# Kernel tuning notes

Measured on AMD Instinct MI355X. Metric: run time of the kernel, lower is better.

Reference implementation:

```python
"""Bidirectional hybrid encoder block (1 layer): Griffin-style gated parallel merge of
(A) a centred short gated convolution mixer (LFM2/Hymba style) and
(B) bidirectional chunked gated linear attention (GLA) with a low-rank gated state,
both Mamba-style widened with a SiLU output gate, inside sandwich RMSNorm, with 16
Hymba-style learned meta tokens prepended to every sequence and dropped at the end.

Inputs:  x (BATCH, SEQ, D_MODEL) float32 plus per-layer parameters (leading DEPTH axis).
Output:  (BATCH, SEQ, D_MODEL).
"""
import jax, jax.numpy as jnp
from jax import lax
import numpy as np

D_MODEL = 1024
BATCH = 32
SEQ = 2048
DEPTH = 1

N_META = 16
D_CONV = D_MODEL
CONV_WIDTH = 3
GLA_HEADS = 4
DK = D_MODEL // 2
DV = D_MODEL
HEAD_K = DK // GLA_HEADS
HEAD_V = DV // GLA_HEADS
GATE_RANK = 16
GATE_NORMALIZER = 16.0
CHUNK = 64
EPS = 1e-6
IN_SPLITS = (D_CONV, D_CONV, D_CONV, D_CONV, DK, DK, DV, DV, GATE_RANK, GATE_RANK, D_MODEL, D_MODEL)
N_IN = sum(IN_SPLITS)


def rms_norm(x, g):
    xf = x.astype(jnp.float32)
    y = xf * lax.rsqrt(jnp.mean(xf * xf, axis=-1, keepdims=True) + EPS)
    return (y * g.astype(jnp.float32)).astype(x.dtype)


def short_conv_centred(u, w):
    half = CONV_WIDTH // 2
    L = u.shape[1]
    up = jnp.pad(u, ((0, 0), (half, half), (0, 0)))
    return sum(up[:, i:i + L] * w[i] for i in range(CONV_WIDTH))


def to_chunks(t, pad_front, pad_back, n_heads, head_dim):
    t = jnp.pad(t, ((0, 0), (pad_front, pad_back), (0, 0)))
    bn, lp, _ = t.shape
    t = t.reshape(bn, lp // CHUNK, CHUNK, n_heads, head_dim)
    return t.transpose(0, 3, 1, 2, 4)


def gla_chunked(q, k, v, g, strict):
    bn, nh, _, c, dk = q.shape
    dv = v.shape[-1]
    b = jnp.cumsum(g.astype(jnp.float32), axis=3)
    q_in = q * jnp.exp(b)
    k_in = k * jnp.exp(-b)
    scores = jnp.einsum('bhncd,bhnjd->bhncj', q_in, k_in)
    mask = jnp.tril(jnp.ones((c, c), dtype=bool), k=-1 if strict else 0)
    scores = jnp.where(mask, scores, 0.0)
    o_intra = jnp.einsum('bhncj,bhnje->bhnce', scores, v)
    b_last = b[..., -1:, :]
    k_dec = k * jnp.exp(b_last - b)
    decay = jnp.exp(b_last[..., 0, :])

    def step(state, xs):
        q_n, k_n, v_n, d_n = xs
        o_n = jnp.einsum('bhcd,bhde->bhce', q_n, state)
        state = state * d_n[..., None] + jnp.einsum('bhcd,bhce->bhde', k_n, v_n)
        return state, o_n

    xs = tuple(jnp.moveaxis(t, 2, 0) for t in (q_in, k_dec, v, decay))
    s0 = jnp.zeros((bn, nh, dk, dv), jnp.float32)
    _, o_inter = lax.scan(step, s0, xs)
    return o_intra + jnp.moveaxis(o_inter, 0, 2)


def hybrid_layer(h, g_pre, w_in, conv_w, w_gate_f, b_gate_f, w_gate_b, b_gate_b,
                 gla_g, w_out_c, w_out_g, w_out, g_post):
    bn, L, _ = h.shape
    pad_front = (-N_META) % CHUNK
    pad_back = (-(L - N_META)) % CHUNK
    u = rms_norm(h, g_pre)
    proj = jnp.einsum('bld,dn->bln', u, w_in)
    split_idx = np.cumsum(IN_SPLITS)[:-1].tolist()
    (c_b, c_c, c_x, c_z, q, k, v, r, lr_f, lr_b, m_a, m_b) = jnp.split(proj, split_idx, axis=-1)

    y_conv = c_b * short_conv_centred(c_c * c_x, conv_w) * jax.nn.silu(c_z)
    p_conv = jnp.einsum('blc,cd->bld', y_conv, w_out_c)

    g_f = jax.nn.log_sigmoid((lr_f @ w_gate_f + b_gate_f).astype(jnp.float32)) / GATE_NORMALIZER
    g_b = jax.nn.log_sigmoid((lr_b @ w_gate_b + b_gate_b).astype(jnp.float32)) / GATE_NORMALIZER
    qc = to_chunks(q * (HEAD_K ** -0.5), pad_front, pad_back, GLA_HEADS, HEAD_K)
    kc = to_chunks(k, pad_front, pad_back, GLA_HEADS, HEAD_K)
    vc = to_chunks(v, pad_front, pad_back, GLA_HEADS, HEAD_V)
    gfc = to_chunks(g_f, pad_front, pad_back, GLA_HEADS, HEAD_K)
    gbc = to_chunks(g_b, pad_front, pad_back, GLA_HEADS, HEAD_K)
    rev = lambda t: jnp.flip(t, axis=(2, 3))
    o_f = gla_chunked(qc, kc, vc, gfc, strict=False)
    o_b = rev(gla_chunked(rev(qc), rev(kc), rev(vc), rev(gbc), strict=True))
    o = (o_f + o_b).transpose(0, 2, 3, 1, 4).reshape(bn, -1, GLA_HEADS, HEAD_V)
    o = o[:, pad_front:pad_front + L]
    o = rms_norm(o, gla_g).reshape(bn, L, DV).astype(h.dtype)
    y_gla = o * jax.nn.silu(r)
    p_gla = jnp.einsum('blc,cd->bld', y_gla, w_out_g)

    merged = jax.nn.sigmoid(m_a) * p_conv + jax.nn.sigmoid(m_b) * p_gla
    out = jnp.einsum('bld,de->ble', merged, w_out)
    return h + rms_norm(out, g_post)


def setup_inputs(seed: int = 0) -> dict:
    key = jax.random.key(seed)
    ks = jax.random.split(key, 16)
    nrm = lambda k, shape, scale: jax.random.normal(k, shape, jnp.float32) * scale
    return {
        "x": nrm(ks[0], (BATCH, SEQ, D_MODEL), 1.0),
        "meta_tokens": nrm(ks[1], (N_META, D_MODEL), 1.0),
        "norm_pre": 1.0 + nrm(ks[2], (DEPTH, D_MODEL), 0.05),
        "w_in": nrm(ks[3], (DEPTH, D_MODEL, N_IN), D_MODEL ** -0.5),
        "conv_w": nrm(ks[4], (DEPTH, CONV_WIDTH, D_CONV), CONV_WIDTH ** -0.5),
        "w_gate_fwd": nrm(ks[5], (DEPTH, GATE_RANK, DK), GATE_RANK ** -0.5),
        "b_gate_fwd": nrm(ks[6], (DEPTH, DK), 0.1),
        "w_gate_bwd": nrm(ks[7], (DEPTH, GATE_RANK, DK), GATE_RANK ** -0.5),
        "b_gate_bwd": nrm(ks[8], (DEPTH, DK), 0.1),
        "gla_norm": 1.0 + nrm(ks[9], (DEPTH, HEAD_V), 0.05),
        "w_out_conv": nrm(ks[10], (DEPTH, D_CONV, D_MODEL), D_CONV ** -0.5),
        "w_out_gla": nrm(ks[11], (DEPTH, DV, D_MODEL), DV ** -0.5),
        "w_merge_out": nrm(ks[12], (DEPTH, D_MODEL, D_MODEL), D_MODEL ** -0.5),
        "norm_post": 1.0 + nrm(ks[13], (DEPTH, D_MODEL), 0.05),
    }


def reference(x, meta_tokens, norm_pre, w_in, conv_w, w_gate_fwd, b_gate_fwd, w_gate_bwd,
              b_gate_bwd, gla_norm, w_out_conv, w_out_gla, w_merge_out, norm_post):
    bn = x.shape[0]
    meta = jnp.broadcast_to(meta_tokens[None].astype(x.dtype), (bn, N_META, D_MODEL))
    h = jnp.concatenate([meta, x], axis=1)
    for l in range(DEPTH):
        h = hybrid_layer(h, norm_pre[l], w_in[l], conv_w[l], w_gate_fwd[l], b_gate_fwd[l],
                         w_gate_bwd[l], b_gate_bwd[l], gla_norm[l], w_out_conv[l],
                         w_out_gla[l], w_merge_out[l], norm_post[l])
    return h[:, N_META:]
```

## Files before the change

### kernel.hip

```cpp
#include <hip/hip_runtime.h>
#include <hip/hip_cooperative_groups.h>
#include <cstdio>
#include <cstdint>
namespace cg = cooperative_groups;

#define LAS __attribute__((address_space(3)))
typedef unsigned short bf16_t;
typedef short bf16x8 __attribute__((ext_vector_type(8)));
typedef short s16x4 __attribute__((ext_vector_type(4)));
typedef float f32x4 __attribute__((ext_vector_type(4)));
typedef float f32x2 __attribute__((ext_vector_type(2)));
typedef float f32x16 __attribute__((ext_vector_type(16)));
typedef unsigned u32x4 __attribute__((ext_vector_type(4)));
typedef unsigned u32x2 __attribute__((ext_vector_type(2)));
typedef __bf16 bf2_t __attribute__((ext_vector_type(2)));

__device__ __forceinline__ unsigned pk2(float lo, float hi) { f32x2 v = {lo, hi}; bf2_t b = __builtin_convertvector(v, bf2_t); return __builtin_bit_cast(unsigned, b); }
__device__ __forceinline__ float bflo(unsigned w) { return __builtin_bit_cast(float, w << 16); }
__device__ __forceinline__ float bfhi(unsigned w) { return __builtin_bit_cast(float, w & 0xffff0000u); }
__device__ __forceinline__ float sigm(float x) { return __builtin_amdgcn_rcpf(1.f + __expf(-x)); }
#define LDS_WAIT() asm volatile("s_waitcnt lgkmcnt(0)" ::: "memory")
#define LBAR() do { asm volatile("s_waitcnt lgkmcnt(0)" ::: "memory"); __builtin_amdgcn_s_barrier(); asm volatile("" ::: "memory"); } while (0)

typedef __amdgpu_buffer_rsrc_t rsrc_t;
typedef unsigned v4u_t __attribute__((__vector_size__(16)));
__device__ __forceinline__ rsrc_t mk_rsrc(const void* p, unsigned bytes) { return __builtin_amdgcn_make_buffer_rsrc((void*)p, (short)0, (int)bytes, 0x00020000); }
__device__ __forceinline__ u32x4 bld128(rsrc_t r, unsigned voff, unsigned soff) { return __builtin_bit_cast(u32x4, __builtin_amdgcn_raw_buffer_load_b128(r, (int)voff, (int)soff, 0)); }
__device__ __forceinline__ void bst128(u32x4 v, rsrc_t r, unsigned voff, unsigned soff) { __builtin_amdgcn_raw_buffer_store_b128(__builtin_bit_cast(v4u_t, v), r, (int)voff, (int)soff, 0); }

constexpr int NB = 32, T = 2048, D = 1024, M = NB * T;
constexpr int NIN = 9248, NSLOT = 9472;
constexpr int NH = 4, DK = 128, DV = 256, CH = 64;
constexpr float EPS = 1e-6f;
constexpr int O_CB = 0, O_CC = 1024, O_CX = 2048, O_CZ = 3072, O_Q = 4096, O_K = 4608, O_V = 5120, O_R = 6144, O_LRF = 7168, O_LRB = 7184, O_MA = 7200, O_MB = 8224;

constexpr size_t MiB = 1u << 20;
constexpr size_t WS_WIN = 1 * MiB, WS_WMG = 20 * MiB, WS_WOUT = 24 * MiB, WS_META = 26 * MiB, WS_LR = 27 * MiB, WS_STATS = 35 * MiB;
constexpr size_t WS_P = 64 * MiB, WS_A2 = 192 * MiB, WS_V = 448 * MiB, WS_SA = 576 * MiB, WS_SB = 704 * MiB, WS_OB = 832 * MiB, WS_END = 960 * MiB;
constexpr size_t WS_SIDEP = 40 * MiB, WS_SIDEG = 44 * MiB;
constexpr size_t WS_MERGED = WS_OB;
constexpr size_t WS_U = WS_P, WS_RMS = 52 * MiB;
constexpr size_t WS_RAW = WS_V;
constexpr size_t META_K = 0, META_V = 65536, META_LR = 65536 + 131072, META_CC = META_LR + 8192, META_CX = META_CC + 4096;
constexpr size_t DO_U = 0, DO_OF = 0, DO_Q = 128 * MiB, DO_K = 192 * MiB;

namespace pg8 {
constexpr int BM = 256, BK = 64, HALF = 128, HTB = HALF * BK * 2, STAGE_BYTES = 8 * HTB, NXCD = 8, WGM = 8;
__host__ __device__ __forceinline__ int lds_byte(int r, int c) { const int st = (r >> 4) * 2 + (c >> 5), rr = r & 15, cc = c & 31, ob = rr * 64 + cc * 2; return st * 1024 + (ob ^ (((ob >> 9) & 1) << 5)); }
__host__ __device__ __forceinline__ void stage_rc(int b, int& R, int& C) { const int st = b / 1024, sb = b % 1024, swz = sb ^ (((sb >> 9) & 1) << 5); R = (st >> 1) * 16 + swz / 64; C = (st & 1) * 32 + (swz % 64) / 2; }
struct Unit { int pm, pn; };
struct Gemm { const bf16_t* A; const bf16_t* Bt; int M, N, K; };
struct StaticOrder {
    int nM, nN, nwg, G, c;
    __host__ __device__ void init(int M_, int N_, int G_, int c_) { nM = M_ / BM; nN = N_ / BM; nwg = nM * nN; G = G_; c = c_; }
    __host__ __device__ bool next(int i, Unit& u) const {
        const long L = (long)i * G + c; if (L >= nwg) return false;
        int wgid = (int)L; { const int q = nwg / NXCD, r = nwg % NXCD, xcd = wgid % NXCD, off = wgid / NXCD; wgid = (xcd < r ? xcd * (q + 1) : r * (q + 1) + (xcd - r) * q) + off; }
        const int nig = WGM * nN, gid = wgid / nig, fm = gid * WGM, gsz = (nM - fm) < WGM ? (nM - fm) : WGM;
        u.pm = fm + ((wgid % nig) % gsz); u.pn = (wgid % nig) / gsz; return true;
    }
};

__device__ __forceinline__ float sig_fast(float x) { return __builtin_amdgcn_rcpf(1.f + __builtin_amdgcn_exp2f(-1.4426950408889634f * x)); }
struct EpiProj {
    static constexpr bool AFTER_DRAIN = false, MID = false;
    bf16_t *SIDEP, *SIDEG, *A2, *Q, *K, *V, *RA, *SB; float* LR; const float* convw; LAS unsigned char* stage;
    __device__ __forceinline__ void mid(f32x4 (&)[2][2][4][2], const Unit&, int, int, int, int) const {}
    __device__ __forceinline__ void plain(const f32x4 (&acc)[2][2][4][2], bf16_t* base, int ld, int row0, int col0, float scale) const {
#pragma unroll
        for (int ai = 0; ai < 2; ++ai)
#pragma unroll
            for (int m = 0; m < 4; ++m) {
                bf16_t* rowp = base + (size_t)(row0 + ai * HALF + m * 16) * ld + col0;
#pragma unroll
                for (int bj = 0; bj < 2; ++bj) {
                    const f32x4 v0 = acc[ai][bj][m][0] * scale, v1 = acc[ai][bj][m][1] * scale;
                    *(u32x4*)(rowp + bj * HALF) = (u32x4){pk2(v0[0], v0[1]), pk2(v0[2], v0[3]), pk2(v1[0], v1[1]), pk2(v1[2], v1[3])};
                }
            }
    }
    __device__ __forceinline__ void operator()(const f32x4 (&acc)[2][2][4][2], const Unit& u, int wr, int wc, int fr, int fq) const {
        const int row0 = u.pm * BM + wr * 64 + fr; const int pn = u.pn;
        if (pn < 16) {
            const int ch0 = pn * 64 + wc * 16 + fq * 4;
            const f32x4 w0 = *(const f32x4*)(convw + ch0), w1 = *(const f32x4*)(convw + D + ch0), w2 = *(const f32x4*)(convw + 2 * D + ch0);
            LAS unsigned char* stg = stage + (fr + 1) * 32 + fq * 8;
#pragma unroll
            for (int ai = 0; ai < 2; ++ai) {
                f32x4 p[4], g[4];
#pragma unroll
                for (int m = 0; m < 4; ++m) {
                    const f32x4 cb = acc[ai][0][m][0], cc = acc[ai][0][m][1], cx = acc[ai][1][m][0], cz = acc[ai][1][m][1];
                    p[m] = cc * cx; g[m] = cb * cz;
#pragma unroll
                    for (int e = 0; e < 4; ++e) g[m][e] *= sig_fast(cz[e]);
                    *(LAS u32x2*)(stg + m * 512) = (u32x2){pk2(p[m][0], p[m][1]), pk2(p[m][2], p[m][3])};
                }
                asm volatile("s_waitcnt lgkmcnt(0)" ::: "memory");
                const int run = u.pm * 4 + ai * 2 + wr;
#pragma unroll
                for (int m = 0; m < 4; ++m) {
                    const size_t row = (size_t)(row0 + ai * HALF + m * 16);
                    const u32x2 a = *(const LAS u32x2*)(stg + m * 512 - 32), b = *(const LAS u32x2*)(stg + m * 512 + 32);
                    const f32x4 pm = {bflo(a.x), bfhi(a.x), bflo(a.y), bfhi(a.y)}, pp = {bflo(b.x), bfhi(b.x), bflo(b.y), bfhi(b.y)};
                    const f32x4 y = g[m] * (w0 * pm + w1 * p[m] + w2 * pp);
                    *(u32x2*)(A2 + row * (2 * D) + ch0) = (u32x2){pk2(y[0], y[1]), pk2(y[2], y[3])};
                    if ((m == 0 && fr == 0) || (m == 3 && fr == 15)) {
                        const size_t so = ((size_t)run * 2 + (m == 3 ? 1 : 0)) * D + ch0;
                        *(u32x2*)(SIDEP + so) = (u32x2){pk2(p[m][0], p[m][1]), pk2(p[m][2], p[m][3])};
                        *(u32x2*)(SIDEG + so) = (u32x2){pk2(g[m][0], g[m][1]), pk2(g[m][2], g[m][3])};
                    }
                }
                asm volatile("" ::: "memory");
            }
        } else if (pn < 24) {
            const int col0 = wc * 32 + fq * 8;
            if (pn < 18)      plain(acc, Q, 512, row0, (pn - 16) * 256 + col0, 0.08838834764831845f);
            else if (pn < 20) plain(acc, K, 512, row0, (pn - 18) * 256 + col0, 1.f);
            else              plain(acc, V, D, row0, (pn - 20) * 256 + col0, 1.f);
        } else if (pn < 28) {
            plain(acc, A2, 2 * D, row0, D + (pn - 24) * 256 + wc * 32 + fq * 8, 1.f);
        } else if (pn < 36) {
            const int col0 = (pn - 28) * 128 + wc * 32 + fq * 8;
#pragma unroll
            for (int ai = 0; ai < 2; ++ai)
#pragma unroll
                for (int m = 0; m < 4; ++m) {
                    const size_t off = (size_t)(row0 + ai * HALF + m * 16) * D + col0;
                    float ra[8], sb[8];
#pragma unroll
                    for (int n = 0; n < 2; ++n)
#pragma unroll
                        for (int e = 0; e < 4; ++e) {
                            const float ea = 1.f + __builtin_amdgcn_exp2f(-1.4426950408889634f * acc[ai][0][m][n][e]), eb = 1.f + __builtin_amdgcn_exp2f(-1.4426950408889634f * acc[ai][1][m][n][e]);
                            ra[4 * n + e] = eb * __builtin_amdgcn_rcpf(ea); sb[4 * n + e] = __builtin_amdgcn_rcpf(eb);
                        }
                    *(u32x4*)(RA + off) = (u32x4){pk2(ra[0], ra[1]), pk2(ra[2], ra[3]), pk2(ra[4], ra[5]), pk2(ra[6], ra[7])};
                    *(u32x4*)(SB + off) = (u32x4){pk2(sb[0], sb[1]), pk2(sb[2], sb[3]), pk2(sb[4], sb[5]), pk2(sb[6], sb[7])};
                }
        } else {
            if (wc == 0) {
#pragma unroll
                for (int ai = 0; ai < 2; ++ai)
#pragma unroll
                    for (int m = 0; m < 4; ++m) {
                        float* rowp = LR + (size_t)(row0 + ai * HALF + m * 16) * 32 + 4 * fq;
                        *(f32x4*)(rowp) = acc[ai][0][m][0]; *(f32x4*)(rowp + 16) = acc[ai][0][m][1];
                    }
            }
        }
    }
};
struct EpiMerge {
    static constexpr bool AFTER_DRAIN = false, MID = true;
    const bf16_t *SA, *SB; bf16_t* O;
    __device__ __forceinline__ void mid(f32x4 (&acc)[2][2][4][2], const Unit& u, int wr, int wc, int fr, int fq) const {
        const rsrc_t ra = mk_rsrc(SA, (unsigned)((size_t)M * D * 2));
        const unsigned voff = (unsigned)((wr * 64 + fr) * D + wc * 32 + fq * 8) * 2u;
        const unsigned uoff = (unsigned)(u.pm * BM * D + u.pn * BM) * 2u;
#pragma unroll
        for (int ai = 0; ai < 2; ++ai)
#pragma unroll
            for (int m = 0; m < 4; ++m)
#pragma unroll
                for (int bj = 0; bj < 2; ++bj) {
                    const unsigned so = uoff + (unsigned)((ai * HALF + m * 16) * D + bj * HALF) * 2u;
                    const u32x4 a = bld128(ra, voff, so);
                    acc[ai][bj][m][0] *= (f32x4){bflo(a.x), bfhi(a.x), bflo(a.y), bfhi(a.y)}; acc[ai][bj][m][1] *= (f32x4){bflo(a.z), bfhi(a.z), bflo(a.w), bfhi(a.w)};
                }
    }
    __device__ __forceinline__ void operator()(const f32x4 (&acc)[2][2][4][2], const Unit& u, int wr, int wc, int fr, int fq) const {
        const rsrc_t rb = mk_rsrc(SB, (unsigned)((size_t)M * D * 2)), ro = mk_rsrc(O, (unsigned)((size_t)M * D * 2));
        const unsigned voff = (unsigned)((wr * 64 + fr) * D + wc * 32 + fq * 8) * 2u;
        const unsigned uoff = (unsigned)(u.pm * BM * D + u.pn * BM) * 2u;
#pragma unroll
        for (int ai = 0; ai < 2; ++ai)
#pragma unroll
            for (int m = 0; m < 4; ++m)
#pragma unroll
                for (int bj = 0; bj < 2; ++bj) {
                    const unsigned so = uoff + (unsigned)((ai * HALF + m * 16) * D + bj * HALF) * 2u;
                    const u32x4 b = bld128(rb, voff, so);
                    const f32x4 v0 = acc[ai][bj][m][0], v1 = acc[ai][bj][m][1];
                    u32x4 w;
                    w.x = pk2(v0[0] * bflo(b.x), v0[1] * bfhi(b.x)); w.y = pk2(v0[2] * bflo(b.y), v0[3] * bfhi(b.y));
                    w.z = pk2(v1[0] * bflo(b.z), v1[1] * bfhi(b.z)); w.w = pk2(v1[2] * bflo(b.w), v1[3] * bfhi(b.w));
                    bst128(w, ro, voff, so);
                }
    }
};
struct EpiOut {
    static constexpr bool AFTER_DRAIN = false, MID = false;
    bf16_t* C; float* stats;
    __device__ __forceinline__ void mid(f32x4 (&)[2][2][4][2], const Unit&, int, int, int, int) const {}
    __device__ __forceinline__ void operator()(const f32x4 (&acc)[2][2][4][2], const Unit& u, int wr, int wc, int fr, int fq) const {
        const int row0 = u.pm * BM + wr * 64 + fr, col0 = u.pn * BM + wc * 32 + 8 * fq;
#pragma unroll
        for (int ai = 0; ai < 2; ++ai)
#pragma unroll
            for (int m = 0; m < 4; ++m) {
                const size_t row = (size_t)(row0 + ai * HALF + m * 16);
                bf16_t* rowp = C + row * D + col0; float s = 0.f;
#pragma unroll
                for (int bj = 0; bj < 2; ++bj) {
                    const f32x4 v0 = acc[ai][bj][m][0], v1 = acc[ai][bj][m][1];
                    s += ((v0[0] * v0[0] + v0[1] * v0[1]) + (v0[2] * v0[2] + v0[3] * v0[3])) + ((v1[0] * v1[0] + v1[1] * v1[1]) + (v1[2] * v1[2] + v1[3] * v1[3]));
                    *(u32x4*)(rowp + bj * HALF) = (u32x4){pk2(v0[0], v0[1]), pk2(v0[2], v0[3]), pk2(v1[0], v1[1]), pk2(v1[2], v1[3])};
                }
                s += __shfl_xor(s, 16); s += __shfl_xor(s, 32);
                if (fq == 0) stats[row * 16 + u.pn * 4 + wc] = s;
            }
    }
};

template <class Epi, class Sched>
__device__ __forceinline__ void gemm_phase(LAS unsigned char* lds, const Gemm g, const Sched& S, const Epi& E) {
    const int tid = threadIdx.x, wid = __builtin_amdgcn_readfirstlane(tid >> 6), lane = tid & 63, wr = wid >> 2, wc = wid & 3, fr = lane & 15, fq = lane >> 4;
    const int K = g.K, nt = K / BK;
    unsigned voffA[2];
#pragma unroll
    for (int i = 0; i < 2; ++i) { int R, C; stage_rc(tid * 16 + i * 8192, R, C); voffA[i] = (unsigned)(R * K + C) * 2u; }
    const size_t kstep = (size_t)(BK * 2);
    const size_t hstep = (size_t)HALF * K * 2;
    const size_t tstep = 2 * hstep;
    const unsigned ldsw = (unsigned)wid * 1024u;
    const int aoff = lds_byte(wr * 64 + fr, fq * 8), boff = lds_byte(wc * 32 + fr, fq * 8);
#define PG8_SA(b, h) (((b) * 2 + (h)) * HTB)
#define PG8_SB(b, h) ((4 + (b) * 2 + (h)) * HTB)
#define PG8_STAGE(bufoff, gbase) do { _Pragma("unroll") for (int _i = 0; _i < 2; ++_i) \
        __builtin_amdgcn_global_load_lds((const unsigned*)((const char*)(gbase) + voffA[_i]), (LAS unsigned*)(lds + (bufoff) + ldsw + _i * 8192), 16, 0, 0); } while (0)
#define PG8_LDA(dst, b, h) do { _Pragma("unroll") for (int m = 0; m < 4; ++m) _Pragma("unroll") for (int k = 0; k < 2; ++k) dst[m][k] = *(const LAS bf16x8*)(lds + PG8_SA(b, h) + aoff + m * 2048 + k * 1024); } while (0)
#define PG8_LDB(dst, b, h) do { _Pragma("unroll") for (int n = 0; n < 2; ++n) _Pragma("unroll") for (int k = 0; k < 2; ++k) dst[n][k] = *(const LAS bf16x8*)(lds + PG8_SB(b, h) + boff + n * 2048 + k * 1024); } while (0)
#define PG8_MMA(ai, bj, At, Bt) do { __builtin_amdgcn_s_setprio(1); _Pragma("unroll") for (int m = 0; m < 4; ++m) _Pragma("unroll") for (int n = 0; n < 2; ++n) _Pragma("unroll") for (int k = 0; k < 2; ++k) \
        acc[ai][bj][m][n] = __builtin_amdgcn_mfma_f32_16x16x32_bf16(Bt[n][k], At[m][k], acc[ai][bj][m][n], 0, 0, 0); __builtin_amdgcn_s_setprio(0); } while (0)
#define PG8_WAIT_V(n) asm volatile("s_waitcnt vmcnt(" #n ")" ::: "memory")
#define PG8_WAIT_L(n) asm volatile("s_waitcnt lgkmcnt(" #n ")" ::: "memory")
#define PG8_BAR __builtin_amdgcn_s_barrier()
#define PG8_SCHED __builtin_amdgcn_sched_barrier(0)
    Unit cur, nxt; int ui = 0;
    if (!S.next(0, cur)) return;
    f32x4 acc[2][2][4][2];
#pragma unroll
    for (int a = 0; a < 2; ++a)
#pragma unroll
        for (int b = 0; b < 2; ++b)
#pragma unroll
            for (int m = 0; m < 4; ++m)
#pragma unroll
                for (int n = 0; n < 2; ++n) acc[a][b][m][n] = (f32x4){0.f, 0.f, 0.f, 0.f};
    bf16x8 At[4][2], B0[2][2], B1[2][2];
    const char* cA = (const char*)g.A + (size_t)cur.pm * tstep; const char* cB = (const char*)g.Bt + (size_t)cur.pn * tstep;
    PG8_STAGE(PG8_SB(0, 0), cB); PG8_STAGE(PG8_SB(0, 1), cB + hstep); PG8_STAGE(PG8_SA(0, 0), cA); PG8_STAGE(PG8_SA(0, 1), cA + hstep);
    if (wr == 1) PG8_BAR;
    PG8_WAIT_V(2); PG8_BAR;
    PG8_STAGE(PG8_SB(1, 0), cB + kstep); PG8_STAGE(PG8_SA(1, 0), cA + kstep); PG8_STAGE(PG8_SB(1, 1), cB + hstep + kstep);
    PG8_WAIT_V(6); PG8_BAR;
    for (;;) {
        const bool has_next = S.next(ui + 1, nxt);
        const char* nA = has_next ? (const char*)g.A + (size_t)nxt.pm * tstep : cA; const char* nB = has_next ? (const char*)g.Bt + (size_t)nxt.pn * tstep : cB;
        for (int part = 0; part < (Epi::MID ? 2 : 1); ++part) {
        const int t_lo = part ? (nt >> 1) : 0, t_hi = (Epi::MID && part == 0) ? (nt >> 1) : nt;
        if constexpr (Epi::MID) { if (part == 1) E.mid(acc, cur, wr, wc, fr, fq); }
        for (int t = t_lo; t < t_hi; t += 2) {
            const bool last = (t == nt - 2);
            const char* a1 = cA + (size_t)(t + 1) * kstep;
            const char* a2 = last ? nA : cA + (size_t)(t + 2) * kstep; const char* b2 = last ? nB : cB + (size_t)(t + 2) * kstep;
            const char* a3 = a2 + kstep; const char* b3 = b2 + kstep;
            PG8_LDB(B0, 0, 0); PG8_LDB(B1, 0, 1); PG8_SCHED; PG8_LDA(At, 0, 0); PG8_STAGE(PG8_SA(1, 1), a1 + hstep);
            PG8_WAIT_V(8); PG8_WAIT_L(0); PG8_BAR; PG8_MMA(0, 0, At, B0); PG8_MMA(0, 1, At, B1); PG8_BAR; PG8_SCHED;
            PG8_LDA(At, 0, 1); PG8_STAGE(PG8_SB(0, 0), b2); PG8_STAGE(PG8_SB(0, 1), b2 + hstep); PG8_STAGE(PG8_SA(0, 0), a2);
            PG8_WAIT_V(8); PG8_WAIT_L(0); PG8_BAR; PG8_MMA(1, 0, At, B0); PG8_MMA(1, 1, At, B1); PG8_BAR; PG8_SCHED;
            PG8_LDB(B0, 1, 0); PG8_LDB(B1, 1, 1); PG8_SCHED; PG8_LDA(At, 1, 0); PG8_STAGE(PG8_SA(0, 1), a2 + hstep);
            PG8_WAIT_V(8); PG8_WAIT_L(0); PG8_BAR; PG8_MMA(0, 0, At, B0); PG8_MMA(0, 1, At, B1); PG8_BAR; PG8_SCHED;
            PG8_LDA(At, 1, 1); PG8_STAGE(PG8_SB(1, 0), b3); PG8_STAGE(PG8_SB(1, 1), b3 + hstep); PG8_STAGE(PG8_SA(1, 0), a3);
            PG8_WAIT_V(8); PG8_WAIT_L(0); PG8_BAR; PG8_MMA(1, 0, At, B0); PG8_MMA(1, 1, At, B1); PG8_BAR; PG8_SCHED;
        }
        }
        if (wr == 0) PG8_BAR;
        E(acc, cur, wr, wc, fr, fq);
        if (!has_next) break;
#pragma unroll
        for (int a = 0; a < 2; ++a)
#pragma unroll
            for (int b = 0; b < 2; ++b)
#pragma unroll
                for (int m = 0; m < 4; ++m)
#pragma unroll
                    for (int n = 0; n < 2; ++n) acc[a][b][m][n] = (f32x4){0.f, 0.f, 0.f, 0.f};
        cur = nxt; cA = nA; cB = nB; ++ui;
        if (wr == 1) PG8_BAR;
    }
    PG8_WAIT_V(0);
    PG8_BAR;
#undef PG8_SA
#undef PG8_SB
#undef PG8_STAGE
#undef PG8_LDA
#undef PG8_LDB
#undef PG8_MMA
#undef PG8_WAIT_V
#undef PG8_WAIT_L
#undef PG8_BAR
#undef PG8_SCHED
}
}

#define XB_TMO      128
#define XB_XCNT(j)  (256  + 64 * (j))
#define XB_XSUB(j)  (1280 + 64 * (j))
#define XB_XGEN(j)  (2304 + 64 * (j))
#define XB_TOP      3328
#define XB_TOPGEN   3392
#define XCD_BAR_WORDS 3456
#define XB_SPIN_CAP (1u << 18)
__device__ __forceinline__ unsigned xb_ld(unsigned* p)              { return __hip_atomic_load(p, __ATOMIC_RELAXED, __HIP_MEMORY_SCOPE_AGENT); }
__device__ __forceinline__ unsigned xb_add(unsigned* p, unsigned v) { return __hip_atomic_fetch_add(p, v, __ATOMIC_RELAXED, __HIP_MEMORY_SCOPE_AGENT); }
__device__ __forceinline__ unsigned xb_xcc_id() { return (unsigned)__builtin_amdgcn_s_getreg((3 << 11) | 20) & 0xFu; }
#define XB_SPIN(cond, bar) do { unsigned _sp = 0; while (cond) { __builtin_amdgcn_s_sleep(1); \
    if ((++_sp & 255u) == 0u) { if (xb_ld(&(bar)[XB_TMO])) break; if (_sp > XB_SPIN_CAP) { atomicAdd(&(bar)[XB_TMO], 1u); break; } } } } while (0)
struct XcdBarrier { unsigned* bar; unsigned x; volatile LAS unsigned* st; };
__device__ __forceinline__ XcdBarrier xcd_barrier_post(unsigned* bar, volatile LAS unsigned* st) {
    XcdBarrier b; b.bar = bar; b.x = xb_xcc_id(); b.st = st;
    if (threadIdx.x == 0) (void)xb_add(&bar[XB_XCNT(b.x)], 1u);
    return b;
}
__device__ __forceinline__ void xcd_barrier_complete(unsigned* bar, unsigned x, unsigned& nloc, unsigned& nx) {
    const unsigned G = gridDim.x * gridDim.y * gridDim.z;
    unsigned sum, cnt, mine, sp = 0u;
    for (;;) {
        sum = 0u; cnt = 0u; mine = 0u;
#pragma unroll
        for (unsigned j = 0; j < 16; ++j) { const unsigned c = xb_ld(&bar[XB_XCNT(j)]); sum += c; cnt += (c > 0u) ? 1u : 0u; mine = (j == x) ? c : mine; }
        if (sum == G) break;
        __builtin_amdgcn_s_sleep(1);
        if ((++sp & 255u) == 0u) { if (xb_ld(&bar[XB_TMO])) break; if (sp > XB_SPIN_CAP) { atomicAdd(&bar[XB_TMO], 1u); break; } }
    }
    nloc = mine > 0u ? mine : 1u; nx = cnt > 0u ? cnt : 1u;
}
__device__ __forceinline__ void xcd_barrier(const XcdBarrier& b) {
    asm volatile("s_waitcnt vmcnt(0)" ::: "memory");
    __syncthreads();
    if (threadIdx.x == 0) {
        unsigned* bar = b.bar;
        __builtin_amdgcn_s_waitcnt(0);
        unsigned nloc = b.st[0], nx = b.st[1];
        if (nloc == 0u) { xcd_barrier_complete(bar, b.x, nloc, nx); b.st[0] = nloc; b.st[1] = nx; }
        const unsigned old = xb_add(&bar[XB_XSUB(b.x)], 1u);
        const unsigned gen = old / nloc;
        if (old + 1u == (gen + 1u) * nloc) {
            __builtin_amdgcn_fence(__ATOMIC_RELEASE, "agent");
            asm volatile("s_waitcnt vmcnt(0)" ::: "memory");
            const unsigned og = xb_add(&bar[XB_TOP], 1u);
            const unsigned tg = og / nx;
            if (og + 1u == (tg + 1u) * nx) xb_add(&bar[XB_TOPGEN], 1u);
            else XB_SPIN(xb_ld(&bar[XB_TOPGEN]) == tg, bar);
            __builtin_amdgcn_fence(__ATOMIC_ACQUIRE, "agent");
            xb_add(&bar[XB_XGEN(b.x)], 1u);
            asm volatile("s_waitcnt vmcnt(0)" ::: "memory");
        } else {
            XB_SPIN(xb_ld(&bar[XB_XGEN(b.x)]) == gen, bar);
            __builtin_amdgcn_fence(__ATOMIC_ACQUIRE, "agent");
            asm volatile("s_waitcnt vmcnt(0)" ::: "memory");
        }
    }
    __syncthreads();
}

namespace gla {
constexpr int QS = 272, SS = 144;
constexpr int L_QI = 0, L_KI = 17408, L_KD = 34816, L_V = 51200, L_ST = 83968, L_E = 93184, L_TOTP = 125952, L_DEC = 126976, L_O = 128000, L_GN = 160768, L_END = 161792;
__device__ __forceinline__ int v_st(int k, int c) { const int kk = (k & ~0xC) | ((k & 4) << 1) | ((k & 8) >> 1); return ((kk >> 3) * 4 + (c >> 5)) * 512 + ((kk & 7) * 32 + (c & 31)) * 2; }
__device__ __forceinline__ int v_rd_base(int lane) { return ((lane & 3) << 3) | (((lane >> 2) & 3) << 6) | (((lane >> 4) & 1) << 5) | (((lane >> 5) & 1) << 8); }
__host__ __device__ constexpr int v_rd_off(int d0, int ks, int half) { return d0 * 512 + ks * 4096 + half * 2048; }
__device__ __forceinline__ s16x4 tr_read(const LAS unsigned char* p) { return __builtin_bit_cast(s16x4, __builtin_amdgcn_ds_read_tr16_b64_v4i16((LAS s16x4*)p)); }
__device__ __forceinline__ bf16x8 cat8(s16x4 lo, s16x4 hi) { return __builtin_shufflevector(lo, hi, 0, 1, 2, 3, 4, 5, 6, 7); }
#define MFMA32(a, b, c) __builtin_amdgcn_mfma_f32_32x32x16_bf16((a), (b), (c), 0, 0, 0)
#define MFMA16(a, b, c) __builtin_amdgcn_mfma_f32_16x16x32_bf16((a), (b), (c), 0, 0, 0)

struct Tensors {
    const bf16_t *Q, *K, *V; const float* LR;
    const bf16_t *Kmeta, *Vmeta; const float* LRmeta;
    const float *wgf, *bgf, *wgb, *bgb;
    bf16_t *OF, *OB;
    bf16_t* A2; const float* gn;
};

__device__ __forceinline__ void unit(LAS unsigned char* lds, const Tensors& X, int b, int h, int dir, const XcdBarrier& xbar) {
    const int tid = threadIdx.x, lane = tid & 63, wid = __builtin_amdgcn_readfirstlane(tid >> 6), r32 = lane & 31, hi = lane >> 5;
    const int nsteps = dir ? 32 : 33, nmid = dir ? 16 : 17;
    if (tid < 64) *(LAS f32x4*)(lds + L_GN + tid * 16) = *(const f32x4*)(X.gn + tid * 4);
    if (wid < 4) {
        const int w = wid;
        f32x16 S[2][4];
#pragma unroll
        for (int ex = 0; ex < 2; ++ex)
#pragma unroll
            for (int i = 0; i < 4; ++i)
#pragma unroll
                for (int r = 0; r < 16; ++r) S[ex][i][r] = 0.f;
        const LAS unsigned char* const r_sc = lds + (lane & 15) * QS + (lane >> 4) * 16;
        LAS unsigned char* const w_st = lds + L_ST + (lane & 15) * SS + (lane >> 4) * 8;
        const LAS unsigned char* const r_qi = lds + L_QI + r32 * QS + hi * 8;
        const LAS unsigned char* const r_st = lds + L_ST + r32 * SS + hi * 16;
        const LAS unsigned char* const r_dec = lds + L_DEC + hi * 16;
        const LAS unsigned char* const vb0 = lds + L_V + (w >> 1) * 16384 + ((2 * w) & 3) * 512 + v_rd_base(lane);
        const LAS unsigned char* const kdbase = lds + L_KD + v_rd_base(lane);
        LAS unsigned char* const w_o = lds + L_O + (4 * hi) * 512 + (64 * w + r32) * 2;
        for (int n = -1; n < nsteps; ++n) {
            if (n == nmid) xcd_barrier(xbar);
            const bool second = n >= nmid;
            const int parM = (n & 1) * 512;
#pragma unroll
            for (int ti = 0; ti < 4; ++ti) {
                const int tj = w;
                f32x4 sc = {0.f, 0.f, 0.f, 0.f};
                if (dir == 0 ? (tj <= ti) : (tj >= ti)) {
                    const LAS unsigned char* pa = r_sc + L_KI + tj * (16 * QS); const LAS unsigned char* pb = r_sc + L_QI + ti * (16 * QS);
#pragma unroll
                    for (int ks = 0; ks < 4; ++ks) sc = MFMA16(*(const LAS bf16x8*)(pa + ks * 64), *(const LAS bf16x8*)(pb + ks * 64), sc);
                }
                const int i = 16 * ti + (lane & 15), j0 = 16 * tj + 4 * (lane >> 4);
#pragma unroll
                for (int r = 0; r < 4; ++r) { const int j = j0 + r; const bool keep = dir == 0 ? (j <= i) : (j > i); if (!keep) sc[r] = 0.f; }
                *(LAS u32x2*)(w_st + ti * (16 * SS) + tj * 32) = (u32x2){pk2(sc[0], sc[1]), pk2(sc[2], sc[3])};
            }
            f32x16 o[2][2];
#pragma unroll
            for (int ex = 0; ex < 2; ++ex)
#pragma unroll
                for (int r = 0; r < 16; ++r) { o[ex][0][r] = 0.f; o[ex][1][r] = 0.f; }
            {
                bf16x8 af[2][2];
#define GLA_LDQ(buf, step_) do { _Pragma("unroll") for (int it_ = 0; it_ < 2; ++it_) { const LAS unsigned char* p_ = r_qi + it_ * (32 * QS) + ((step_) >> 1) * 64 + ((step_) & 1) * 32; \
                    af[buf][it_] = cat8(*(const LAS s16x4*)(p_), *(const LAS s16x4*)(p_ + 16)); } } while (0)
                GLA_LDQ(0, 0);
#pragma unroll
                for (int st = 0; st < 8; ++st) {
                    const int dt = st >> 1, s = st & 1;
                    if (st < 7) GLA_LDQ((st + 1) & 1, st + 1);
#pragma unroll
                    for (int ex = 0; ex < 2; ++ex) {
                        u32x4 bw; bw.x = pk2(S[ex][dt][8 * s + 0], S[ex][dt][8 * s + 1]); bw.y = pk2(S[ex][dt][8 * s + 2], S[ex][dt][8 * s + 3]);
                        bw.z = pk2(S[ex][dt][8 * s + 4], S[ex][dt][8 * s + 5]); bw.w = pk2(S[ex][dt][8 * s + 6], S[ex][dt][8 * s + 7]);
                        const bf16x8 bfr = __builtin_bit_cast(bf16x8, bw);
#pragma unroll
                        for (int it = 0; it < 2; ++it) o[ex][it] = MFMA32(af[st & 1][it], bfr, o[ex][it]);
                    }
                }
#undef GLA_LDQ
            }
            LBAR();
#pragma unroll
            for (int ex = 0; ex < 2; ++ex) {
#pragma unroll
                for (int ks = 0; ks < 4; ++ks) {
                    const bf16x8 bv = cat8(tr_read(vb0 + ex * 512 + v_rd_off(0, ks, 0)), tr_read(vb0 + ex * 512 + v_rd_off(0, ks, 1)));
#pragma unroll
                    for (int it = 0; it < 2; ++it) o[ex][it] = MFMA32(*(const LAS bf16x8*)(r_st + it * (32 * SS) + ks * 32), bv, o[ex][it]);
                }
#pragma unroll
                for (int it = 0; it < 2; ++it)
#pragma unroll
                    for (int r = 0; r < 16; ++r) *(LAS bf16_t*)(w_o + ex * 64 + (32 * it + (r & 3) + 8 * (r >> 2)) * 512) = (bf16_t)(pk2(o[ex][it][r], 0.f) & 0xffffu);
            }
            LBAR();
            {
                bf16x8 Bv[2][4];
#pragma unroll
                for (int ex = 0; ex < 2; ++ex)
#pragma unroll
                    for (int ks = 0; ks < 4; ++ks) Bv[ex][ks] = cat8(tr_read(vb0 + ex * 512 + v_rd_off(0, ks, 0)), tr_read(vb0 + ex * 512 + v_rd_off(0, ks, 1)));
                bf16x8 kf[2][4];
#define GLA_LDK(buf, dt_) do { _Pragma("unroll") for (int ks_ = 0; ks_ < 4; ++ks_) kf[buf][ks_] = cat8(tr_read(kdbase + v_rd_off((dt_), ks_, 0)), tr_read(kdbase + v_rd_off((dt_), ks_, 1))); } while (0)
                GLA_LDK(0, 0);
#pragma unroll
                for (int dt = 0; dt < 4; ++dt) {
                    if (dt < 3) GLA_LDK((dt + 1) & 1, dt + 1);
#pragma unroll
                    for (int g4 = 0; g4 < 4; ++g4) {
                        const f32x4 dc = *(const LAS f32x4*)(r_dec + parM + dt * 128 + g4 * 32);
#pragma unroll
                        for (int x = 0; x < 4; ++x) { S[0][dt][4 * g4 + x] *= dc[x]; S[1][dt][4 * g4 + x] *= dc[x]; }
                    }
#pragma unroll
                    for (int ex = 0; ex < 2; ++ex)
#pragma unroll
                        for (int ks = 0; ks < 4; ++ks) S[ex][dt] = MFMA32(kf[dt & 1][ks], Bv[ex][ks], S[ex][dt]);
                }
#undef GLA_LDK
            }
            if (n < 0) {
#pragma unroll
                for (int ex = 0; ex < 2; ++ex)
#pragma unroll
                    for (int i = 0; i < 4; ++i)
#pragma unroll
                        for (int r = 0; r < 16; ++r) S[ex][i][r] = 0.f;
            }
            LBAR();
        }
    } else {
        const int w4 = wid - 4, ptid = tid - 256;
        const int gd = w4 * 32 + r32;
        const float* wg = dir ? X.wgb : X.wgf; const float* bg = dir ? X.bgb : X.bgf;
        bf16x8 Bhi, Blo;
        {
            float wv[8]; unsigned whi[4], wlo[4];
#pragma unroll
            for (int jj = 0; jj < 8; ++jj) wv[jj] = wg[(8 * hi + jj) * 512 + h * DK + gd];
#pragma unroll
            for (int p = 0; p < 4; ++p) { whi[p] = pk2(wv[2 * p], wv[2 * p + 1]); wlo[p] = pk2(wv[2 * p] - bflo(whi[p]), wv[2 * p + 1] - bfhi(whi[p])); }
            Bhi = __builtin_bit_cast(bf16x8, (u32x4){whi[0], whi[1], whi[2], whi[3]}); Blo = __builtin_bit_cast(bf16x8, (u32x4){wlo[0], wlo[1], wlo[2], wlo[3]});
        }
        const float bias = bg[h * DK + gd];
        u32x4 qreg[4], kreg[4], vreg[8]; f32x4 lrreg[2][2];
        const int qj0 = ptid >> 4, qo = ptid & 15;
        const int prow = ptid >> 4, pc = (ptid & 15) * 16;
        const unsigned lo_qk = (unsigned)(qj0 * 512 + qo * 8), lo_v = (unsigned)(qj0 * D + qo * 8), lo_lr = (unsigned)(r32 * 32 + 8 * hi);
#define GLA_CHUNK_PTRS(step_) const int s_ = (step_); const bf16_t *qp_, *kp_, *vp_; const float* lp_; \
        if (dir == 0 && s_ == 0) { qp_ = X.Kmeta + h * DK; kp_ = qp_; vp_ = X.Vmeta + h * DV; lp_ = X.LRmeta; } \
        else { const int c_ = dir ? (31 - s_) : (s_ - 1); const size_t rb_ = (size_t)b * T + (size_t)c_ * CH; \
               qp_ = X.Q + rb_ * 512 + h * DK; kp_ = X.K + rb_ * 512 + h * DK; vp_ = X.V + rb_ * D + h * DV; lp_ = X.LR + rb_ * 32 + dir * 16; } \
        (void)qp_; (void)kp_; (void)vp_; (void)lp_;
#define GLA_LOAD_QK(step_) do { GLA_CHUNK_PTRS(step_) _Pragma("unroll") for (int it = 0; it < 4; ++it) { qreg[it] = *(const u32x4*)((qp_ + it * 16 * 512) + lo_qk); kreg[it] = *(const u32x4*)((kp_ + it * 16 * 512) + lo_qk); } } while (0)
#define GLA_LOAD_V(step_) do { GLA_CHUNK_PTRS(step_) _Pragma("unroll") for (int itr = 0; itr < 4; ++itr) _Pragma("unroll") for (int itp = 0; itp < 2; ++itp) vreg[itr * 2 + itp] = *(const u32x4*)((vp_ + (16 * itr) * D + itp * 128) + lo_v); } while (0)
#define GLA_STORE_V() do { _Pragma("unroll") for (int itr = 0; itr < 4; ++itr) _Pragma("unroll") for (int itp = 0; itp < 2; ++itp) *(LAS u32x4*)(w_v + itr * 4096 + itp * 16384) = vreg[itr * 2 + itp]; } while (0)
#define GLA_LOAD_LR(step_) do { GLA_CHUNK_PTRS(step_) _Pragma("unroll") for (int tj = 0; tj < 2; ++tj) { lrreg[tj][0] = *(const f32x4*)((lp_ + tj * 32 * 32) + lo_lr); lrreg[tj][1] = *(const f32x4*)((lp_ + tj * 32 * 32 + 4) + lo_lr); } } while (0)
#define GLA_CLAMP(s_) ((s_) < nsteps ? (s_) : nsteps - 1)
        GLA_LOAD_LR(0);
        LAS unsigned char* const w_e = lds + L_E + ((4 * hi) * 128 + gd) * 4;
        const LAS unsigned char* const r_e = lds + L_E + (qj0 * 128 + qo * 8) * 4;
        const LAS unsigned char* const r_dc = lds + L_DEC + qo * 32;
        LAS unsigned char* const w_qi = lds + L_QI + qj0 * QS + qo * 16;
        LAS unsigned char* const w_kd = lds + L_KD + v_st(qj0, qo * 8);
        LAS unsigned char* const w_v = lds + L_V + v_st(qj0, qo * 8);
        const LAS unsigned char* const r_o = lds + L_O + prow * 512 + pc * 2;
        const LAS unsigned char* const r_gn = lds + L_GN + pc * 4;
        unsigned kd[4][4];
#pragma unroll
        for (int it = 0; it < 4; ++it)
#pragma unroll
            for (int p = 0; p < 4; ++p) kd[it][p] = 0u;
        for (int n = -1; n < nsteps; ++n) {
            if (n == nmid) xcd_barrier(xbar);
            const bool second = n >= nmid;
            const int parP = ((n + 1) & 1) * 512;
            if (n >= 0) {
#pragma unroll
                for (int it = 0; it < 4; ++it) *(LAS u32x4*)(w_kd + it * 4096) = (u32x4){kd[it][0], kd[it][1], kd[it][2], kd[it][3]};
            }
            GLA_LOAD_QK(GLA_CLAMP(n + 1));
            {
                float base = 0.f;
#define GLA_GATE_TILE(tj) do { \
                    const f32x4 l0 = lrreg[tj][0], l1 = lrreg[tj][1]; \
                    unsigned ah[4], al[4]; \
                    ah[0] = pk2(l0[0], l0[1]); ah[1] = pk2(l0[2], l0[3]); ah[2] = pk2(l1[0], l1[1]); ah[3] = pk2(l1[2], l1[3]); \
                    al[0] = pk2(l0[0] - bflo(ah[0]), l0[1] - bfhi(ah[0])); al[1] = pk2(l0[2] - bflo(ah[1]), l0[3] - bfhi(ah[1])); \
                    al[2] = pk2(l1[0] - bflo(ah[2]), l1[1] - bfhi(ah[2])); al[3] = pk2(l1[2] - bflo(ah[3]), l1[3] - bfhi(ah[3])); \
                    const bf16x8 Ahi = __builtin_bit_cast(bf16x8, (u32x4){ah[0], ah[1], ah[2], ah[3]}), Alo = __builtin_bit_cast(bf16x8, (u32x4){al[0], al[1], al[2], al[3]}); \
                    f32x16 z; \
                    _Pragma("unroll") for (int r = 0; r < 16; ++r) z[r] = 0.f; \
                    z = MFMA32(Ahi, Bhi, z); z = MFMA32(Ahi, Blo, z); z = MFMA32(Alo, Bhi, z); \
                    float e[16], G[4], PG[4]; \
                    _Pragma("unroll") for (int g4 = 0; g4 < 4; ++g4) { \
                        float gv[4]; \
                        _Pragma("unroll") for (int x = 0; x < 4; ++x) { const float zz = z[4 * g4 + x] + bias; \
                            gv[x] = (fminf(zz, 0.f) - 0.6931471805599453f * __builtin_amdgcn_logf(1.f + __builtin_amdgcn_exp2f(-1.4426950408889634f * fabsf(zz)))) * 0.0625f; } \
                        if (dir == 0) { e[4 * g4] = gv[0]; e[4 * g4 + 1] = gv[0] + gv[1]; e[4 * g4 + 2] = e[4 * g4 + 1] + gv[2]; e[4 * g4 + 3] = e[4 * g4 + 2] + gv[3]; G[g4] = e[4 * g4 + 3]; } \
                        else          { e[4 * g4 + 3] = gv[3]; e[4 * g4 + 2] = gv[3] + gv[2]; e[4 * g4 + 1] = e[4 * g4 + 2] + gv[1]; e[4 * g4] = e[4 * g4 + 1] + gv[0]; G[g4] = e[4 * g4]; } \
                        PG[g4] = __shfl_xor(G[g4], 32); \
                    } \
                    float pre[4], run = base; \
                    if (dir == 0) { _Pragma("unroll") for (int g4 = 0; g4 < 4; ++g4) { pre[g4] = run + (hi ? PG[g4] : 0.f); run += G[g4] + PG[g4]; } } \
                    else          { _Pragma("unroll") for (int g4 = 3; g4 >= 0; --g4) { pre[g4] = run + (hi ? 0.f : PG[g4]); run += G[g4] + PG[g4]; } } \
                    base = run; \
                    _Pragma("unroll") for (int r = 0; r < 16; ++r) *(LAS float*)(w_e + (32 * (tj) + 8 * (r >> 2) + (r & 3)) * 512) = (e[r] + pre[r >> 2]) * 1.4426950408889634f; \
                } while (0)
                if (dir == 0) { GLA_GATE_TILE(0); GLA_GATE_TILE(1); } else { GLA_GATE_TILE(1); GLA_GATE_TILE(0); }
#undef GLA_GATE_TILE
                if (hi == 0) *(LAS float*)(lds + L_DEC + parP + gd * 4) = __builtin_amdgcn_exp2f(1.4426950408889634f * base);
            }
            if (n >= 0) GLA_STORE_V();

            LBAR();
            GLA_LOAD_LR(GLA_CLAMP(n + 2));
#pragma unroll
            for (int it = 0; it < 4; ++it) {
                const f32x4 e0 = *(const LAS f32x4*)(r_e + it * 8192), e1 = *(const LAS f32x4*)(r_e + it * 8192 + 16);
                const f32x4 t0 = *(const LAS f32x4*)(r_dc + parP), t1 = *(const LAS f32x4*)(r_dc + parP + 16);
                const float ev[8] = {e0[0], e0[1], e0[2], e0[3], e1[0], e1[1], e1[2], e1[3]}, tv[8] = {t0[0], t0[1], t0[2], t0[3], t1[0], t1[1], t1[2], t1[3]};
                const unsigned qw[4] = {qreg[it].x, qreg[it].y, qreg[it].z, qreg[it].w}, kw[4] = {kreg[it].x, kreg[it].y, kreg[it].z, kreg[it].w};
                unsigned qi[4], ki[4];
#pragma unroll
                for (int p = 0; p < 4; ++p) {
                    const float q0 = bflo(qw[p]), q1 = bfhi(qw[p]);
                    const float k0 = bflo(kw[p]) * __builtin_amdgcn_exp2f(-ev[2 * p]), k1 = bfhi(kw[p]) * __builtin_amdgcn_exp2f(-ev[2 * p + 1]);
                    qi[p] = pk2(q0 * __builtin_amdgcn_exp2f(ev[2 * p]), q1 * __builtin_amdgcn_exp2f(ev[2 * p + 1]));
                    ki[p] = pk2(k0, k1);
                    kd[it][p] = pk2(k0 * tv[2 * p], k1 * tv[2 * p + 1]);
                }
                *(LAS u32x4*)(w_qi + it * 16 * QS) = (u32x4){qi[0], qi[1], qi[2], qi[3]};
                *(LAS u32x4*)(w_qi + (L_KI - L_QI) + it * 16 * QS) = (u32x4){ki[0], ki[1], ki[2], ki[3]};
                __builtin_amdgcn_sched_barrier(0);
            }
            if (!second) {
                LBAR();
                if (n >= 0 && !(dir == 0 && n == 0)) {
                    const int c = dir ? (31 - n) : (n - 1);
                    bf16_t* ob_ = (dir ? X.OB : X.OF) + ((size_t)b * T + (size_t)c * CH) * D + h * DV;
                    const unsigned lo_o = (unsigned)(prow * D + pc);
#pragma unroll
                    for (int sub = 0; sub < 4; ++sub) {
                        const u32x4 a0 = *(const LAS u32x4*)(r_o + sub * (16 * 512)), a1 = *(const LAS u32x4*)(r_o + sub * (16 * 512) + 16);
                        bf16_t* po_ = ob_ + (lo_o + (unsigned)(16 * sub * D));
                        *(u32x4*)(po_) = a0; *(u32x4*)(po_ + 8) = a1;
                    }
                }
            } else {
                u32x4 oo[2][2], rr4[2][2];
                const int c = dir ? (31 - n) : (n - 1);
                const bf16_t* ob_ = (dir ? X.OF : X.OB) + ((size_t)b * T + (size_t)c * CH) * D + h * DV;
                bf16_t* rb2_ = X.A2 + ((size_t)b * T + (size_t)c * CH) * (2 * D) + D + h * DV;
                const unsigned lo_o = (unsigned)(prow * D + pc), lo_r = (unsigned)(prow * (2 * D) + pc);
#define GLA_ROWLOAD(slot_, sub_) do { const bf16_t* po_ = ob_ + (lo_o + (unsigned)(16 * (sub_) * D)); const bf16_t* pr_ = rb2_ + (lo_r + (unsigned)(16 * (sub_) * 2 * D)); \
                    oo[slot_][0] = *(const u32x4*)(po_); oo[slot_][1] = *(const u32x4*)(po_ + 8); rr4[slot_][0] = *(const u32x4*)(pr_); rr4[slot_][1] = *(const u32x4*)(pr_ + 8); } while (0)
                GLA_ROWLOAD(0, 0); GLA_ROWLOAD(1, 1);
                LBAR();
#pragma unroll
                for (int sub = 0; sub < 4; ++sub) {
                    bf16_t* py = rb2_ + (lo_r + (unsigned)(16 * sub * 2 * D));
                    float v[16]; float ss = 0.f;
#pragma unroll
                    for (int q = 0; q < 2; ++q) {
                        const u32x4 mine = *(const LAS u32x4*)(r_o + sub * (16 * 512) + 16 * q), oth = oo[sub & 1][q];
                        v[8 * q + 0] = bflo(mine.x) + bflo(oth.x); v[8 * q + 1] = bfhi(mine.x) + bfhi(oth.x); v[8 * q + 2] = bflo(mine.y) + bflo(oth.y); v[8 * q + 3] = bfhi(mine.y) + bfhi(oth.y);
                        v[8 * q + 4] = bflo(mine.z) + bflo(oth.z); v[8 * q + 5] = bfhi(mine.z) + bfhi(oth.z); v[8 * q + 6] = bflo(mine.w) + bflo(oth.w); v[8 * q + 7] = bfhi(mine.w) + bfhi(oth.w);
                    }
                    const u32x4 rw0 = rr4[sub & 1][0], rw1 = rr4[sub & 1][1];
                    if (sub < 2) GLA_ROWLOAD(sub & 1, sub + 2);
#pragma unroll
                    for (int e2 = 0; e2 < 16; ++e2) ss += v[e2] * v[e2];
                    ss += __shfl_xor(ss, 1); ss += __shfl_xor(ss, 2); ss += __shfl_xor(ss, 4); ss += __shfl_xor(ss, 8);
                    const float rstd = 1.0f / sqrtf(ss * (1.f / DV) + EPS);
#pragma unroll
                    for (int q = 0; q < 2; ++q) {
                        const f32x4 g0 = *(const LAS f32x4*)(r_gn + 32 * q), g1 = *(const LAS f32x4*)(r_gn + 32 * q + 16);
                        const u32x4 rw = q ? rw1 : rw0;
                        const float rv[8] = {bflo(rw.x), bfhi(rw.x), bflo(rw.y), bfhi(rw.y), bflo(rw.z), bfhi(rw.z), bflo(rw.w), bfhi(rw.w)};
                        const float gg[8] = {g0[0], g0[1], g0[2], g0[3], g1[0], g1[1], g1[2], g1[3]};
                        float zz[8];
#pragma unroll
                        for (int e2 = 0; e2 < 8; ++e2) zz[e2] = v[8 * q + e2] * rstd * gg[e2] * rv[e2] * sigm(rv[e2]);
                        *(u32x4*)(py + 8 * q) = (u32x4){pk2(zz[0], zz[1]), pk2(zz[2], zz[3]), pk2(zz[4], zz[5]), pk2(zz[6], zz[7])};
                    }
                }
#undef GLA_ROWLOAD
            }
            GLA_LOAD_V(GLA_CLAMP(n + 1));
            LBAR();
        }
#undef GLA_CHUNK_PTRS
#undef GLA_LOAD_QK
#undef GLA_LOAD_V
#undef GLA_STORE_V
#undef GLA_LOAD_LR
#undef GLA_CLAMP
    }
}
}

constexpr int NWAVES = 8, LDS_BYTES = 162304, MISC_OFF = 162048, CONV_STG = 131072, CONV_STG_WAVE = 2304;
constexpr size_t WS_CTL = 0, CTL_BYTES = 16384;
struct Args { const float* in[14]; float* out; unsigned char* ws; int ph_lo, ph_hi; };
struct Frame {
    LAS unsigned char* lds; int tid, lane, wave, G, vcu;
    const float *x, *meta, *g_pre, *w_in, *conv_w, *wgf, *bgf, *wgb, *bgb, *gn, *w_oc, *w_og, *w_mo, *g_post;
    float* out; unsigned char* ws;
};
__device__ __forceinline__ int deal_row(int k, int gw, int NGW) { return k * NGW + ((gw + 488 * k) & (NGW - 1)); }
__device__ __forceinline__ float wave_sum(float v) {
#pragma unroll
    for (int o = 1; o < 64; o <<= 1) v += __shfl_xor(v, o);
    return v;
}
__device__ __forceinline__ int win_src_col(int r) {
    const int pn = r >> 8, s = r & 255, bj = s >> 7, wc = (s >> 5) & 3, n = (s >> 4) & 1, fq = (s >> 2) & 3, e = s & 3;
    if (pn < 16) return (2 * bj + n) * 1024 + pn * 64 + wc * 16 + fq * 4 + e;
    const int oc = 128 * bj + 32 * wc + 8 * fq + 4 * n + e;
    if (pn < 18) return O_Q + (pn - 16) * 256 + oc;
    if (pn < 20) return O_K + (pn - 18) * 256 + oc;
    if (pn < 24) return O_V + (pn - 20) * 256 + oc;
    if (pn < 28) return O_R + (pn - 24) * 256 + oc;
    if (pn < 36) return (bj ? O_MB : O_MA) + (pn - 28) * 128 + 32 * wc + 8 * fq + 4 * n + e;
    return s < 32 ? O_LRF + s : -1;
}
__device__ __forceinline__ int perm_col(int r) {
    const int pn = r >> 8, s = r & 255, bj = s >> 7, wc = (s >> 5) & 3, n = (s >> 4) & 1, fq = (s >> 2) & 3, e = s & 3;
    return pn * 256 + 128 * bj + 32 * wc + 8 * fq + 4 * n + e;
}
template <class SrcFn> __device__ __forceinline__ void transpose_item(SrcFn src, bf16_t* Wt, int Kd, int r0, int k0, LAS float* scr, int lane) {
    float tv[32];
#pragma unroll
    for (int i = 0; i < 32; ++i) tv[i] = src(k0 + 2 * i + (lane >> 5), r0 + (lane & 31));
#pragma unroll
    for (int i = 0; i < 32; ++i) scr[(2 * i + (lane >> 5)) * 33 + (lane & 31)] = tv[i];
    LDS_WAIT(); asm volatile("" ::: "memory");
    const int c = lane & 7;
#pragma unroll
    for (int j = 0; j < 4; ++j) { const int n = (lane >> 3) + 8 * j; const LAS float* s = scr + (8 * c) * 33 + n;
        u32x4 o; o.x = pk2(s[0 * 33], s[1 * 33]); o.y = pk2(s[2 * 33], s[3 * 33]); o.z = pk2(s[4 * 33], s[5 * 33]); o.w = pk2(s[6 * 33], s[7 * 33]);
        *(u32x4*)(Wt + (size_t)(r0 + n) * Kd + k0 + 8 * c) = o; }
    LDS_WAIT(); asm volatile("" ::: "memory");
}
constexpr int META_JOBS = 57, META_KQ = 4, META_ITEMS = META_JOBS * META_KQ, META_COLS = META_JOBS * 64;
constexpr size_t WS_MPART = 48 * MiB;
__device__ __forceinline__ void p0_meta(Frame& F, int item) {
    const int job = item >> 2, kq = item & 3;
    LAS float* umT = (LAS float*)F.lds;
    LAS float* red = (LAS float*)(F.lds + 65536);
    for (int rr = 0; rr < 2; ++rr) {
        const int j = 2 * F.wave + rr; const float* mr = F.meta + (size_t)j * D;
        f32x4 v[4]; float s = 0.f;
#pragma unroll
        for (int q = 0; q < 4; ++q) { v[q] = *(const f32x4*)(mr + 4 * F.lane + 256 * q); s += (v[q][0] * v[q][0] + v[q][1] * v[q][1]) + (v[q][2] * v[q][2] + v[q][3] * v[q][3]); }
        const float rstd = 1.0f / sqrtf(wave_sum(s) * (1.f / D) + EPS);
#pragma unroll
        for (int q = 0; q < 4; ++q)
#pragma unroll
            for (int e = 0; e < 4; ++e) { const int col = 4 * F.lane + 256 * q + e; umT[col * 16 + j] = v[q][e] * rstd * F.g_pre[col]; }
    }
    __syncthreads();
    const int ci = job * 64 + F.lane;
    const bool valid = ci < 3600;
    const int src = ci < 2048 ? (O_CC + ci) : (ci < 3584 ? (O_K + (ci - 2048)) : (valid ? O_LRF + (ci - 3584) : 0));
    float acc[16];
#pragma unroll
    for (int j = 0; j < 16; ++j) acc[j] = 0.f;
    const int kbase = kq * 256 + F.wave * 32;
    const float* wp = F.w_in + src + (size_t)kbase * NIN;
    const LAS float* up = umT + kbase * 16;
#pragma unroll 1
    for (int k0 = 0; k0 < 32; k0 += 16) {
        float w[16];
#pragma unroll
        for (int i = 0; i < 16; ++i) w[i] = wp[(size_t)(k0 + i) * NIN];
#pragma unroll
        for (int i = 0; i < 16; ++i) {
            const LAS f32x4* u4 = (const LAS f32x4*)(up + (k0 + i) * 16);
#pragma unroll
            for (int q = 0; q < 4; ++q) { const f32x4 u = u4[q]; acc[4 * q] += w[i] * u[0]; acc[4 * q + 1] += w[i] * u[1]; acc[4 * q + 2] += w[i] * u[2]; acc[4 * q + 3] += w[i] * u[3]; }
            if ((i & 1) == 1) __builtin_amdgcn_sched_barrier(0);
        }
    }
#pragma unroll
    for (int j = 0; j < 16; ++j) red[(F.wave * 16 + j) * 64 + F.lane] = acc[j];
    __syncthreads();
    float* part = (float*)(F.ws + WS_MPART) + (size_t)kq * 16 * META_COLS;
    for (int o = F.tid; o < 1024; o += NWAVES * 64) {
        const int j = o >> 6, c = o & 63;
        float s = 0.f;
#pragma unroll
        for (int w = 0; w < 8; ++w) s += red[(w * 16 + j) * 64 + c];
        part[j * META_COLS + job * 64 + c] = s;
    }
    __syncthreads();
}
__device__ __forceinline__ void meta_reduce(Frame& F, int job) {
    const float* part = (const float*)(F.ws + WS_MPART);
    unsigned char* mb = F.ws + WS_META;
    bf16_t* kmeta = (bf16_t*)(mb + META_K); bf16_t* vmeta = (bf16_t*)(mb + META_V); float* lrm = (float*)(mb + META_LR);
    for (int o = F.tid; o < 1024; o += NWAVES * 64) {
        const int j = o >> 6, c = o & 63, cj = job * 64 + c;
        float s = 0.f;
#pragma unroll
        for (int q = 0; q < META_KQ; ++q) s += part[((size_t)q * 16 + j) * META_COLS + cj];
        if (cj < 1024) { if (j == 15) ((float*)(mb + META_CC))[cj] = s; }
        else if (cj < 2048) { if (j == 15) ((float*)(mb + META_CX))[cj - 1024] = s; }
        else if (cj < 2560) kmeta[(48 + j) * 512 + (cj - 2048)] = (bf16_t)(pk2(s, 0.f) & 0xffffu);
        else if (cj < 3584) vmeta[(48 + j) * 1024 + (cj - 2560)] = (bf16_t)(pk2(s, 0.f) & 0xffffu);
        else if (cj < 3600) { lrm[(48 + j) * 32 + (cj - 3584)] = s; lrm[(48 + j) * 32 + 16 + (cj - 3584)] = 0.f; }
    }
    for (int o = F.tid; o < 48 * 64; o += NWAVES * 64) {
        const int j = o >> 6, cj = job * 64 + (o & 63);
        if (cj >= 2048 && cj < 2560) kmeta[j * 512 + (cj - 2048)] = 0;
        else if (cj >= 2560 && cj < 3584) vmeta[j * 1024 + (cj - 2560)] = 0;
        else if (cj >= 3584 && cj < 3600) { lrm[j * 32 + (cj - 3584)] = 0.f; lrm[j * 32 + 16 + (cj - 3584)] = 0.f; }
    }
}
__device__ __forceinline__ void p0_prologue(Frame& F) {
    if (blockIdx.x < META_ITEMS) p0_meta(F, (int)blockIdx.x);
    LAS float* scr = (LAS float*)(F.lds + F.wave * 16384);
    const int gw = F.vcu * NWAVES + F.wave, NGW = F.G * NWAVES;
    bf16_t* Wt_in = (bf16_t*)(F.ws + WS_WIN); bf16_t* Wt_mg = (bf16_t*)(F.ws + WS_WMG); bf16_t* Wt_out = (bf16_t*)(F.ws + WS_WOUT);
    constexpr int I_IN = (NSLOT / 32) * (D / 64), I_MG = (D / 32) * (2 * D / 64), I_OUT = (D / 32) * (D / 64);
    const float* w_in = F.w_in; const float* w_oc = F.w_oc; const float* w_og = F.w_og; const float* w_mo = F.w_mo;
    for (int it = gw; it < I_IN + I_MG + I_OUT; it += NGW) {
        int r = it;
        if (r < I_IN) { const int rb = r / (D / 64), kb = r % (D / 64);
            transpose_item([=](int k, int row) { const int c = win_src_col(row); return c < 0 ? 0.f : w_in[(size_t)k * NIN + c]; }, Wt_in, D, rb * 32, kb * 64, scr, F.lane); continue; }
        r -= I_IN;
        if (r < I_MG) { const int rb = r / (2 * D / 64), kb = r % (2 * D / 64);
            transpose_item([=](int k, int row) { const int c = perm_col(row); return k < D ? w_oc[(size_t)k * D + c] : w_og[(size_t)(k - D) * D + c]; }, Wt_mg, 2 * D, rb * 32, kb * 64, scr, F.lane); continue; }
        r -= I_MG;
        { const int rb = r / (D / 64), kb = r % (D / 64);
            transpose_item([=](int k, int row) { return w_mo[(size_t)k * D + perm_col(row)]; }, Wt_out, D, rb * 32, kb * 64, scr, F.lane); }
    }
    bf16_t* U = (bf16_t*)(F.ws + WS_U); float* rmsx = (float*)(F.ws + WS_RMS);
    f32x4 gp[4];
#pragma unroll
    for (int q = 0; q < 4; ++q) gp[q] = *(const f32x4*)(F.g_pre + 4 * F.lane + 256 * q);
    for (int k = 0; k < M / NGW; k += 2) {
        const int m = deal_row(k, gw, NGW), m2 = deal_row(k + 1, gw, NGW);
        const float* xr = F.x + (size_t)m * D + 4 * F.lane; const float* xr2 = F.x + (size_t)m2 * D + 4 * F.lane;
        f32x4 v[4], w[4]; float s = 0.f, s2 = 0.f;
#pragma unroll
        for (int q = 0; q < 4; ++q) { v[q] = __builtin_nontemporal_load((const f32x4*)(xr + 256 * q)); w[q] = __builtin_nontemporal_load((const f32x4*)(xr2 + 256 * q)); }
#pragma unroll
        for (int q = 0; q < 4; ++q) { s += (v[q][0] * v[q][0] + v[q][1] * v[q][1]) + (v[q][2] * v[q][2] + v[q][3] * v[q][3]); s2 += (w[q][0] * w[q][0] + w[q][1] * w[q][1]) + (w[q][2] * w[q][2] + w[q][3] * w[q][3]); }
        const float ms = wave_sum(s) * (1.f / D) + EPS, ms2 = wave_sum(s2) * (1.f / D) + EPS;
        const float rstd = 1.0f / sqrtf(ms), rstd2 = 1.0f / sqrtf(ms2);
        if (F.lane == 0) { rmsx[m] = sqrtf(ms); rmsx[m2] = sqrtf(ms2); }
        bf16_t* ur = U + (size_t)m * D + 4 * F.lane; bf16_t* ur2 = U + (size_t)m2 * D + 4 * F.lane;
#pragma unroll
        for (int q = 0; q < 4; ++q) { const f32x4 y = v[q] * rstd * gp[q], y2 = w[q] * rstd2 * gp[q];
            *(u32x2*)(ur + 256 * q) = (u32x2){pk2(y[0], y[1]), pk2(y[2], y[3])}; *(u32x2*)(ur2 + 256 * q) = (u32x2){pk2(y2[0], y2[1]), pk2(y2[2], y2[3])}; }
    }
}
__device__ __forceinline__ void conv_fixup(Frame& F) {
    const int gw = F.vcu * NWAVES + F.wave, NGW = F.G * NWAVES;
    const bf16_t* SP = (const bf16_t*)(F.ws + WS_SIDEP); const bf16_t* SG = (const bf16_t*)(F.ws + WS_SIDEG); bf16_t* A2 = (bf16_t*)(F.ws + WS_A2);
    const float* cc15 = (const float*)(F.ws + WS_META + META_CC); const float* cx15 = (const float*)(F.ws + WS_META + META_CX);
    for (int i = gw; i < M / 32; i += NGW) {
        const int run = i >> 1; const bool first = (i & 1) == 0;
        const int t = run * 64 + (first ? 0 : 63), tl = t & (T - 1);
#pragma unroll
        for (int half = 0; half < 2; ++half) {
            const int c0 = half * 512 + 8 * F.lane;
            const u32x4 yq = *(const u32x4*)(A2 + (size_t)t * (2 * D) + c0);
            const u32x4 gq = *(const u32x4*)(SG + ((size_t)run * 2 + (first ? 0 : 1)) * D + c0);
            float pn_[8];
            if (first ? (tl != 0) : (tl != T - 1)) {
                const u32x4 w = *(const u32x4*)(SP + ((size_t)(first ? run - 1 : run + 1) * 2 + (first ? 1 : 0)) * D + c0);
                pn_[0] = bflo(w.x); pn_[1] = bfhi(w.x); pn_[2] = bflo(w.y); pn_[3] = bfhi(w.y); pn_[4] = bflo(w.z); pn_[5] = bfhi(w.z); pn_[6] = bflo(w.w); pn_[7] = bfhi(w.w);
            } else {
#pragma unroll
                for (int e = 0; e < 8; ++e) pn_[e] = first ? cc15[c0 + e] * cx15[c0 + e] : 0.f;
            }
            const float yv[8] = {bflo(yq.x), bfhi(yq.x), bflo(yq.y), bfhi(yq.y), bflo(yq.z), bfhi(yq.z), bflo(yq.w), bfhi(yq.w)};
            const float gg[8] = {bflo(gq.x), bfhi(gq.x), bflo(gq.y), bfhi(gq.y), bflo(gq.z), bfhi(gq.z), bflo(gq.w), bfhi(gq.w)};
            float y[8];
#pragma unroll
            for (int e = 0; e < 8; ++e) y[e] = yv[e] + gg[e] * F.conv_w[(first ? 0 : 2 * D) + c0 + e] * pn_[e];
            *(u32x4*)(A2 + (size_t)t * (2 * D) + c0) = (u32x4){pk2(y[0], y[1]), pk2(y[2], y[3]), pk2(y[4], y[5]), pk2(y[6], y[7])};
        }
    }
}
__device__ __forceinline__ void p6_final(Frame& F) {
    const int gw = F.vcu * NWAVES + F.wave, NGW = F.G * NWAVES;
    const float* stats = (const float*)(F.ws + WS_STATS); const bf16_t* raw = (const bf16_t*)(F.ws + WS_RAW);
    const bf16_t* U = (const bf16_t*)(F.ws + WS_U); const float* rmsx = (const float*)(F.ws + WS_RMS);
    f32x4 gp[4], gi[4];
#pragma unroll
    for (int q = 0; q < 4; ++q) { gp[q] = *(const f32x4*)(F.g_post + 8 * F.lane + 512 * (q >> 1) + 4 * (q & 1)); const f32x4 g = *(const f32x4*)(F.g_pre + 8 * F.lane + 512 * (q >> 1) + 4 * (q & 1));
        gi[q] = (f32x4){1.f / g[0], 1.f / g[1], 1.f / g[2], 1.f / g[3]}; }
    for (int k = 0; k < M / NGW; ++k) {
        const int m = deal_row(k, gw, NGW);
        const f32x4 s0 = *(const f32x4*)(stats + (size_t)m * 16), s1 = *(const f32x4*)(stats + (size_t)m * 16 + 4), s2 = *(const f32x4*)(stats + (size_t)m * 16 + 8), s3 = *(const f32x4*)(stats + (size_t)m * 16 + 12);
        const float ss = ((s0[0] + s0[1]) + (s0[2] + s0[3])) + ((s1[0] + s1[1]) + (s1[2] + s1[3])) + ((s2[0] + s2[1]) + (s2[2] + s2[3])) + ((s3[0] + s3[1]) + (s3[2] + s3[3]));
        const float rstd = 1.0f / sqrtf(ss * (1.f / D) + EPS), rx = rmsx[m];
        float* orow = F.out + (size_t)m * D + 8 * F.lane; const bf16_t* rr = raw + (size_t)m * D + 8 * F.lane; const bf16_t* ur = U + (size_t)m * D + 8 * F.lane;
#pragma unroll
        for (int hf = 0; hf < 2; ++hf) {
            const u32x4 rw = __builtin_nontemporal_load((const u32x4*)(rr + 512 * hf)), uw = __builtin_nontemporal_load((const u32x4*)(ur + 512 * hf));
            const f32x4 r0 = {bflo(rw.x), bfhi(rw.x), bflo(rw.y), bfhi(rw.y)}, r1 = {bflo(rw.z), bfhi(rw.z), bflo(rw.w), bfhi(rw.w)};
            const f32x4 x0 = (f32x4){bflo(uw.x), bfhi(uw.x), bflo(uw.y), bfhi(uw.y)} * gi[2 * hf] * rx, x1 = (f32x4){bflo(uw.z), bfhi(uw.z), bflo(uw.w), bfhi(uw.w)} * gi[2 * hf + 1] * rx;
            __builtin_nontemporal_store(x0 + r0 * rstd * gp[2 * hf], (f32x4*)(orow + 512 * hf)); __builtin_nontemporal_store(x1 + r1 * rstd * gp[2 * hf + 1], (f32x4*)(orow + 512 * hf + 4));
        }
    }
}

__global__ void __launch_bounds__(NWAVES * 64, 2) fwd_kernel(Args args) {
    extern __shared__ __attribute__((aligned(16))) unsigned char lds_raw[];
    Frame F;
    F.lds = (LAS unsigned char*)lds_raw;
    F.tid = threadIdx.x; F.lane = F.tid & 63; F.wave = __builtin_amdgcn_readfirstlane(F.tid >> 6);
    F.G = gridDim.x; { const int bx = blockIdx.x; F.vcu = (F.G % 8 == 0) ? (bx % 8) * (F.G / 8) + bx / 8 : bx; }
    F.x = args.in[0]; F.meta = args.in[1]; F.g_pre = args.in[2]; F.w_in = args.in[3]; F.conv_w = args.in[4]; F.wgf = args.in[5]; F.bgf = args.in[6];
    F.wgb = args.in[7]; F.bgb = args.in[8]; F.gn = args.in[9]; F.w_oc = args.in[10]; F.w_og = args.in[11]; F.w_mo = args.in[12]; F.g_post = args.in[13];
    F.out = args.out; F.ws = args.ws;
    const int lo = args.ph_lo, hi = args.ph_hi;
#define IN(k) (lo <= (k) && (k) < hi)
    cg::grid_group grid = cg::this_grid();
    if (F.tid < 16) ((volatile LAS unsigned*)(F.lds + MISC_OFF))[F.tid] = 0u;
    __syncthreads();
    const XcdBarrier xbar = xcd_barrier_post((unsigned*)(args.ws + WS_CTL), (volatile LAS unsigned*)(F.lds + MISC_OFF));
#define SEAM(k) do { if (IN(k) && IN((k) + 1)) { if ((k) == 0) grid.sync(); else xcd_barrier(xbar); } } while (0)
    unsigned char* ws = args.ws; unsigned char* dob = (unsigned char*)args.out;
    if (IN(0)) { p0_prologue(F); }
    SEAM(0);
    if (IN(1)) {
        if (blockIdx.x < META_JOBS) meta_reduce(F, (int)blockIdx.x);
        pg8::Gemm g{(const bf16_t*)(ws + WS_U), (const bf16_t*)(ws + WS_WIN), M, NSLOT, D}; pg8::StaticOrder S; S.init(M, NSLOT, F.G, (int)blockIdx.x);
        for (int i = F.tid; i < NWAVES * CONV_STG_WAVE / 4; i += NWAVES * 64) ((LAS unsigned*)(F.lds + CONV_STG))[i] = 0u;
        __syncthreads();
        pg8::EpiProj E{(bf16_t*)(ws + WS_SIDEP), (bf16_t*)(ws + WS_SIDEG), (bf16_t*)(ws + WS_A2), (bf16_t*)(dob + DO_Q), (bf16_t*)(dob + DO_K), (bf16_t*)(ws + WS_V), (bf16_t*)(ws + WS_SA), (bf16_t*)(ws + WS_SB), (float*)(ws + WS_LR),
                       F.conv_w, F.lds + CONV_STG + F.wave * CONV_STG_WAVE};
        pg8::gemm_phase<pg8::EpiProj, pg8::StaticOrder>(F.lds, g, S, E);
    }
    SEAM(1);
    if (IN(2)) {
        conv_fixup(F);
        gla::Tensors X{(const bf16_t*)(dob + DO_Q), (const bf16_t*)(dob + DO_K), (const bf16_t*)(ws + WS_V), (const float*)(ws + WS_LR),
                       (const bf16_t*)(ws + WS_META + META_K), (const bf16_t*)(ws + WS_META + META_V), (const float*)(ws + WS_META + META_LR),
                       F.wgf, F.bgf, F.wgb, F.bgb, (bf16_t*)(dob + DO_OF), (bf16_t*)(ws + WS_OB), (bf16_t*)(ws + WS_A2), F.gn};
        { const int u = (int)blockIdx.x; gla::unit(F.lds, X, u >> 3, (u >> 1) & 3, u & 1, xbar); }
    }
    SEAM(2);
    if (IN(4)) {
        pg8::Gemm g{(const bf16_t*)(ws + WS_A2), (const bf16_t*)(ws + WS_WMG), M, D, 2 * D}; pg8::StaticOrder S; S.init(M, D, F.G, (int)blockIdx.x);
        pg8::EpiMerge E{(const bf16_t*)(ws + WS_SA), (const bf16_t*)(ws + WS_SB), (bf16_t*)(ws + WS_MERGED)};
        pg8::gemm_phase<pg8::EpiMerge, pg8::StaticOrder>(F.lds, g, S, E);
    }
    SEAM(4);
    if (IN(5)) {
        pg8::Gemm g{(const bf16_t*)(ws + WS_MERGED), (const bf16_t*)(ws + WS_WOUT), M, D, D}; pg8::StaticOrder S; S.init(M, D, F.G, (int)blockIdx.x);
        pg8::EpiOut E{(bf16_t*)(ws + WS_RAW), (float*)(ws + WS_STATS)};
        pg8::gemm_phase<pg8::EpiOut, pg8::StaticOrder>(F.lds, g, S, E);
    }
    SEAM(5);
    if (IN(6)) { p6_final(F); }
#undef IN
#undef SEAM
}

extern "C" void kernel_launch(void* const* d_in, const int* in_sizes, int n_in, void* d_out, int out_size, void* d_ws, size_t ws_size, hipStream_t stream) {
    static int grid = 0;
    if (grid == 0) {
        if (n_in != 14 || in_sizes[0] != M * D || out_size != M * D || ws_size < WS_END) {
            fprintf(stderr, "kernel_launch: unexpected shapes (n_in %d, in0 %d, out %d, ws %zu; need ws >= %zu); nothing launched\n", n_in, n_in > 0 ? in_sizes[0] : -1, out_size, ws_size, (size_t)WS_END); grid = -1; return; }
        int dev = 0, cus = 0, per_cu = 0;
        if (hipGetDevice(&dev) != hipSuccess || hipDeviceGetAttribute(&cus, hipDeviceAttributeMultiprocessorCount, dev) != hipSuccess) { grid = -1; return; }
        if (hipFuncSetAttribute((const void*)fwd_kernel, hipFuncAttributeMaxDynamicSharedMemorySize, LDS_BYTES) != hipSuccess) { fprintf(stderr, "kernel_launch: hipFuncSetAttribute failed\n"); grid = -1; return; }
        if (hipOccupancyMaxActiveBlocksPerMultiprocessor(&per_cu, (const void*)fwd_kernel, NWAVES * 64, LDS_BYTES) != hipSuccess || per_cu < 1) { fprintf(stderr, "kernel_launch: occupancy query says %d blocks per CU\n", per_cu); per_cu = 1; }
        (void)hipGetLastError();
        grid = cus;
        if (grid != NB * NH * 2) { fprintf(stderr, "kernel_launch: this kernel needs exactly %d workgroups (one GLA unit each); the device has %d CUs; nothing launched\n", NB * NH * 2, cus); grid = -1; return; }
    }
    if (grid < 0) return;
    Args a{};
    for (int i = 0; i < 14; ++i) a.in[i] = (const float*)d_in[i];
    a.out = (float*)d_out; a.ws = (unsigned char*)d_ws;
    if (hipMemsetAsync((char*)d_ws + WS_CTL, 0, CTL_BYTES, stream) != hipSuccess) { fprintf(stderr, "kernel_launch: memset of the barrier words failed\n"); return; }
    a.ph_lo = 0; a.ph_hi = 7;
    void* params[] = {&a};
    hipError_t e = hipLaunchCooperativeKernel((const void*)fwd_kernel, dim3(grid), dim3(NWAVES * 64), params, LDS_BYTES, stream);
    if (e != hipSuccess) fprintf(stderr, "kernel_launch: cooperative launch failed: %s (grid %d)\n", hipGetErrorString(e), grid);
}
```

Before: 1.909 ms.

## Overlap RMSNorm prologue with input GEMM and block intermediate layouts

The pre-norm prologue now handles only a quarter of the rows. The remaining rows are normalised inside the input-projection GEMM through a sliced schedule with ready counters and dynamic work units, which overlaps the norm with matrix work. The A2, SA/SB and merged intermediates move to a tiled (blocked) layout so the later GEMMs stream contiguous tiles, and epilogue loads are batched ahead of use. It also swaps shuffle reductions for DPP and permlane swaps, uses rsq intrinsics, reverses the tile order in the output GEMM, and picks GLA direction by load. The spin-wait polling and dynamic queue add risk of stalls or ordering bugs.

```diff
diff --git a/kernel.hip b/kernel.hip
--- a/kernel.hip
+++ b/kernel.hip
@@ -19,6 +19,13 @@
 __device__ __forceinline__ float bflo(unsigned w) { return __builtin_bit_cast(float, w << 16); }
 __device__ __forceinline__ float bfhi(unsigned w) { return __builtin_bit_cast(float, w & 0xffff0000u); }
 __device__ __forceinline__ float sigm(float x) { return __builtin_amdgcn_rcpf(1.f + __expf(-x)); }
+template <int CTRL> __device__ __forceinline__ float dpp_mov(float v) { return __builtin_bit_cast(float, __builtin_amdgcn_update_dpp(0, __builtin_bit_cast(int, v), CTRL, 0xF, 0xF, true)); }
+__device__ __forceinline__ float row16_sum(float v) { v += dpp_mov<0xB1>(v); v += dpp_mov<0x4E>(v); v += dpp_mov<0x141>(v); v += dpp_mov<0x140>(v); return v; }
+__device__ __forceinline__ void swap16(unsigned& a, unsigned& b) { asm volatile("s_nop 1\n\tv_permlane16_swap_b32 %0, %1" : "+v"(a), "+v"(b)); }
+__device__ __forceinline__ void swap32(unsigned& a, unsigned& b) { asm volatile("s_nop 1\n\tv_permlane32_swap_b32 %0, %1" : "+v"(a), "+v"(b)); }
+__device__ __forceinline__ float sum_x16(float v) { unsigned a = __builtin_bit_cast(unsigned, v), b = a; swap16(a, b); return __builtin_bit_cast(float, a) + __builtin_bit_cast(float, b); }
+__device__ __forceinline__ float sum_x32(float v) { unsigned a = __builtin_bit_cast(unsigned, v), b = a; swap32(a, b); return __builtin_bit_cast(float, a) + __builtin_bit_cast(float, b); }
+__device__ __forceinline__ float get_x32(float v, int hi) { unsigned a = __builtin_bit_cast(unsigned, v), b = a; swap32(a, b); return __builtin_bit_cast(float, hi ? a : b); }
 #define LDS_WAIT() asm volatile("s_waitcnt lgkmcnt(0)" ::: "memory")
 #define LBAR() do { asm volatile("s_waitcnt lgkmcnt(0)" ::: "memory"); __builtin_amdgcn_s_barrier(); asm volatile("" ::: "memory"); } while (0)
 
@@ -34,6 +41,7 @@
 constexpr float EPS = 1e-6f;
 constexpr int O_CB = 0, O_CC = 1024, O_CX = 2048, O_CZ = 3072, O_Q = 4096, O_K = 4608, O_V = 5120, O_R = 6144, O_LRF = 7168, O_LRB = 7184, O_MA = 7200, O_MB = 8224;
 
+__device__ __forceinline__ size_t a2_off(int row, int col) { return ((size_t)((row >> 8) * 32 + (col >> 6)) * 256 + (size_t)(row & 255)) * 64 + (size_t)(col & 63); }
 constexpr size_t MiB = 1u << 20;
 constexpr size_t WS_WIN = 1 * MiB, WS_WMG = 20 * MiB, WS_WOUT = 24 * MiB, WS_META = 26 * MiB, WS_LR = 27 * MiB, WS_STATS = 35 * MiB;
 constexpr size_t WS_P = 64 * MiB, WS_A2 = 192 * MiB, WS_V = 448 * MiB, WS_SA = 576 * MiB, WS_SB = 704 * MiB, WS_OB = 832 * MiB, WS_END = 960 * MiB;
@@ -44,20 +52,83 @@
 constexpr size_t META_K = 0, META_V = 65536, META_LR = 65536 + 131072, META_CC = META_LR + 8192, META_CX = META_CC + 4096;
 constexpr size_t DO_U = 0, DO_OF = 0, DO_Q = 128 * MiB, DO_K = 192 * MiB;
 
+typedef unsigned v2u_t __attribute__((__vector_size__(8)));
+__device__ __forceinline__ void bst64_wt(u32x2 v, rsrc_t r, unsigned voff, unsigned soff) { __builtin_amdgcn_raw_buffer_store_b64(__builtin_bit_cast(v2u_t, v), r, (int)voff, (int)soff, 17); }
+__device__ __forceinline__ void u_rows8(const float* x, const float* g_pre, unsigned short* U, float* rmsx, unsigned* ready, int m0, int lane) {
+    constexpr int Dd = 1024;
+    const float* xr = x + (size_t)m0 * Dd + 4 * lane;
+    f32x4 v[8][4];
+#pragma unroll
+    for (int r = 0; r < 8; ++r)
+#pragma unroll
+        for (int q = 0; q < 4; ++q) v[r][q] = __builtin_nontemporal_load((const f32x4*)(xr + r * Dd + 256 * q));
+    f32x4 gp[4];
+#pragma unroll
+    for (int q = 0; q < 4; ++q) gp[q] = *(const f32x4*)(g_pre + 4 * lane + 256 * q);
+    const rsrc_t ru = mk_rsrc(U, (unsigned)((size_t)65536 * Dd * 2));
+#pragma unroll
+    for (int r = 0; r < 8; ++r) {
+        float s = 0.f;
+#pragma unroll
+        for (int q = 0; q < 4; ++q) s += (v[r][q][0] * v[r][q][0] + v[r][q][1] * v[r][q][1]) + (v[r][q][2] * v[r][q][2] + v[r][q][3] * v[r][q][3]);
+        const float ms = sum_x32(sum_x16(row16_sum(s))) * (1.f / Dd) + 1e-6f;
+        const float rstd = __builtin_amdgcn_rsqf(ms);
+        if (lane == 0) rmsx[m0 + r] = ms * rstd;
+#pragma unroll
+        for (int q = 0; q < 4; ++q) { const f32x4 y = v[r][q] * rstd * gp[q];
+            bst64_wt((u32x2){pk2(y[0], y[1]), pk2(y[2], y[3])}, ru, (unsigned)(8 * lane + 512 * q), (unsigned)((m0 + r) * (Dd * 2))); }
+    }
+    asm volatile("s_waitcnt vmcnt(0)" ::: "memory");
+    if (lane == 0) (void)__hip_atomic_fetch_add(ready, 1u, __ATOMIC_RELAXED, __HIP_MEMORY_SCOPE_AGENT);
+}
+
 namespace pg8 {
 constexpr int BM = 256, BK = 64, HALF = 128, HTB = HALF * BK * 2, STAGE_BYTES = 8 * HTB, NXCD = 8, WGM = 8;
 __host__ __device__ __forceinline__ int lds_byte(int r, int c) { const int st = (r >> 4) * 2 + (c >> 5), rr = r & 15, cc = c & 31, ob = rr * 64 + cc * 2; return st * 1024 + (ob ^ (((ob >> 9) & 1) << 5)); }
 __host__ __device__ __forceinline__ void stage_rc(int b, int& R, int& C) { const int st = b / 1024, sb = b % 1024, swz = sb ^ (((sb >> 9) & 1) << 5); R = (st >> 1) * 16 + swz / 64; C = (st & 1) * 32 + (swz % 64) / 2; }
 struct Unit { int pm, pn; };
-struct Gemm { const bf16_t* A; const bf16_t* Bt; int M, N, K; };
+struct Gemm { const bf16_t* A; const bf16_t* Bt; int M, N, K; int a_blocked; };
 struct StaticOrder {
-    int nM, nN, nwg, G, c;
+    int nM, nN, nwg, G, c, rev = 0;
     __host__ __device__ void init(int M_, int N_, int G_, int c_) { nM = M_ / BM; nN = N_ / BM; nwg = nM * nN; G = G_; c = c_; }
     __host__ __device__ bool next(int i, Unit& u) const {
+        if (rev) { const int R = nwg / G; if (i >= R) return false; i = R - 1 - i; }
         const long L = (long)i * G + c; if (L >= nwg) return false;
         int wgid = (int)L; { const int q = nwg / NXCD, r = nwg % NXCD, xcd = wgid % NXCD, off = wgid / NXCD; wgid = (xcd < r ? xcd * (q + 1) : r * (q + 1) + (xcd - r) * q) + off; }
         const int nig = WGM * nN, gid = wgid / nig, fm = gid * WGM, gsz = (nM - fm) < WGM ? (nM - fm) : WGM;
         u.pm = fm + ((wgid % nig) % gsz); u.pn = (wgid % nig) / gsz; return true;
+    }
+    static constexpr bool SLICED = false; static constexpr int NSTAT = 1 << 30;
+    __device__ __forceinline__ void a_ready(int) const {}
+    __device__ __forceinline__ void after_unit(int, int, int) const {}
+};
+struct SlicedOrder : StaticOrder {
+    static constexpr bool SLICED = true;
+    static constexpr int NSTAT = 34, NDYN = 768;
+    const float* x; const float* g_pre; unsigned short* U; float* rmsx; unsigned* ready; unsigned* queue; volatile LAS int* slot; unsigned* nunits;
+    __device__ bool next(int i, Unit& u) const {
+        if (i < NSTAT) return StaticOrder::next(i, u);
+        const int d = slot[i & 3]; if (d >= NDYN) return false;
+        const int wgid = (d & 7) * 1184 + 1088 + (d >> 3), w296 = wgid % 296;
+        u.pm = (wgid / 296) * 8 + (w296 & 7); u.pn = w296 >> 3; return true;
+    }
+    __device__ __forceinline__ void a_ready(int g) const { a_ready_x(c & 7, g); }
+    __device__ __forceinline__ void a_ready_x(int xq, int g) const {
+        if (threadIdx.x < 64) {
+            const unsigned* p = ready + 64 * (4 * xq + g);
+            unsigned polls = 0;
+            while ((unsigned)__builtin_amdgcn_readfirstlane(__hip_atomic_load(p, __ATOMIC_RELAXED, __HIP_MEMORY_SCOPE_AGENT)) < 256u) { __builtin_amdgcn_s_sleep(2); if (++polls > (1u << 22)) break; }
+            __builtin_amdgcn_fence(__ATOMIC_ACQUIRE, "agent");
+            asm volatile("s_waitcnt vmcnt(0)" ::: "memory");
+        }
+        asm volatile("" ::: "memory"); __builtin_amdgcn_s_barrier(); asm volatile("" ::: "memory");
+    }
+    __device__ __forceinline__ void after_unit(int ui, int wid, int lane) const {
+        const int s = ui - ((c >> 3) & 7);
+        if (s == 0 || s == 9 || s == 18) {
+            const int g = s / 9 + 1, xq = c & 7, j = c >> 3;
+            u_rows8(x, g_pre, U, rmsx, ready + 64 * (4 * xq + g), (32 * xq + 8 * g) * 256 + 64 * j + 8 * wid, lane);
+        }
     }
 };
 
@@ -104,7 +175,7 @@
                     const u32x2 a = *(const LAS u32x2*)(stg + m * 512 - 32), b = *(const LAS u32x2*)(stg + m * 512 + 32);
                     const f32x4 pm = {bflo(a.x), bfhi(a.x), bflo(a.y), bfhi(a.y)}, pp = {bflo(b.x), bfhi(b.x), bflo(b.y), bfhi(b.y)};
                     const f32x4 y = g[m] * (w0 * pm + w1 * p[m] + w2 * pp);
-                    *(u32x2*)(A2 + row * (2 * D) + ch0) = (u32x2){pk2(y[0], y[1]), pk2(y[2], y[3])};
+                    *(u32x2*)(A2 + a2_off((int)row, ch0)) = (u32x2){pk2(y[0], y[1]), pk2(y[2], y[3])};
                     if ((m == 0 && fr == 0) || (m == 3 && fr == 15)) {
                         const size_t so = ((size_t)run * 2 + (m == 3 ? 1 : 0)) * D + ch0;
                         *(u32x2*)(SIDEP + so) = (u32x2){pk2(p[m][0], p[m][1]), pk2(p[m][2], p[m][3])};
@@ -119,14 +190,22 @@
             else if (pn < 20) plain(acc, K, 512, row0, (pn - 18) * 256 + col0, 1.f);
             else              plain(acc, V, D, row0, (pn - 20) * 256 + col0, 1.f);
         } else if (pn < 28) {
-            plain(acc, A2, 2 * D, row0, D + (pn - 24) * 256 + wc * 32 + fq * 8, 1.f);
+#pragma unroll
+            for (int ai = 0; ai < 2; ++ai)
+#pragma unroll
+                for (int m = 0; m < 4; ++m)
+#pragma unroll
+                    for (int bj = 0; bj < 2; ++bj) {
+                        const f32x4 v0 = acc[ai][bj][m][0], v1 = acc[ai][bj][m][1];
+                        *(u32x4*)(A2 + a2_off(row0 + ai * HALF + m * 16, D + (pn - 24) * 256 + bj * HALF + wc * 32 + fq * 8)) = (u32x4){pk2(v0[0], v0[1]), pk2(v0[2], v0[3]), pk2(v1[0], v1[1]), pk2(v1[2], v1[3])};
+                    }
         } else if (pn < 36) {
             const int col0 = (pn - 28) * 128 + wc * 32 + fq * 8;
 #pragma unroll
             for (int ai = 0; ai < 2; ++ai)
 #pragma unroll
                 for (int m = 0; m < 4; ++m) {
-                    const size_t off = (size_t)(row0 + ai * HALF + m * 16) * D + col0;
+                    const size_t off = ((size_t)(u.pm * 8 + (pn - 28)) * 256 + (size_t)((row0 + ai * HALF + m * 16) & 255)) * 128 + (size_t)(wc * 32 + fq * 8);
                     float ra[8], sb[8];
 #pragma unroll
                     for (int n = 0; n < 2; ++n)
@@ -156,36 +235,52 @@
     const bf16_t *SA, *SB; bf16_t* O;
     __device__ __forceinline__ void mid(f32x4 (&acc)[2][2][4][2], const Unit& u, int wr, int wc, int fr, int fq) const {
         const rsrc_t ra = mk_rsrc(SA, (unsigned)((size_t)M * D * 2));
-        const unsigned voff = (unsigned)((wr * 64 + fr) * D + wc * 32 + fq * 8) * 2u;
-        const unsigned uoff = (unsigned)(u.pm * BM * D + u.pn * BM) * 2u;
+        const unsigned voff = (unsigned)((wr * 64 + fr) * 128 + wc * 32 + fq * 8) * 2u;
+        const unsigned uoff = (unsigned)((u.pm * 8 + u.pn * 2) * 256 * 128) * 2u;
+        u32x4 gv[2][4][2];
 #pragma unroll
         for (int ai = 0; ai < 2; ++ai)
 #pragma unroll
             for (int m = 0; m < 4; ++m)
 #pragma unroll
+                for (int bj = 0; bj < 2; ++bj) gv[ai][m][bj] = bld128(ra, voff, uoff + (unsigned)((bj * 256 + ai * HALF + m * 16) * 128) * 2u);
+        __builtin_amdgcn_sched_barrier(0);
+#pragma unroll
+        for (int ai = 0; ai < 2; ++ai)
+#pragma unroll
+            for (int m = 0; m < 4; ++m)
+#pragma unroll
                 for (int bj = 0; bj < 2; ++bj) {
-                    const unsigned so = uoff + (unsigned)((ai * HALF + m * 16) * D + bj * HALF) * 2u;
-                    const u32x4 a = bld128(ra, voff, so);
+                    const u32x4 a = gv[ai][m][bj];
                     acc[ai][bj][m][0] *= (f32x4){bflo(a.x), bfhi(a.x), bflo(a.y), bfhi(a.y)}; acc[ai][bj][m][1] *= (f32x4){bflo(a.z), bfhi(a.z), bflo(a.w), bfhi(a.w)};
                 }
     }
     __device__ __forceinline__ void operator()(const f32x4 (&acc)[2][2][4][2], const Unit& u, int wr, int wc, int fr, int fq) const {
         const rsrc_t rb = mk_rsrc(SB, (unsigned)((size_t)M * D * 2)), ro = mk_rsrc(O, (unsigned)((size_t)M * D * 2));
-        const unsigned voff = (unsigned)((wr * 64 + fr) * D + wc * 32 + fq * 8) * 2u;
-        const unsigned uoff = (unsigned)(u.pm * BM * D + u.pn * BM) * 2u;
+        const unsigned voff = (unsigned)((wr * 64 + fr) * 128 + wc * 32 + fq * 8) * 2u;
+        const unsigned uoff = (unsigned)((u.pm * 8 + u.pn * 2) * 256 * 128) * 2u;
+        const unsigned voffo = (unsigned)((wr * 64 + fr) * 64 + (wc & 1) * 32 + fq * 8) * 2u;
+        const unsigned uoffo = (unsigned)(((u.pm * 16 + u.pn * 4 + (wc >> 1)) * 256) * 64) * 2u;
+        u32x4 gv[2][4][2];
 #pragma unroll
         for (int ai = 0; ai < 2; ++ai)
 #pragma unroll
             for (int m = 0; m < 4; ++m)
 #pragma unroll
+                for (int bj = 0; bj < 2; ++bj) gv[ai][m][bj] = bld128(rb, voff, uoff + (unsigned)((bj * 256 + ai * HALF + m * 16) * 128) * 2u);
+        __builtin_amdgcn_sched_barrier(0);
+#pragma unroll
+        for (int ai = 0; ai < 2; ++ai)
+#pragma unroll
+            for (int m = 0; m < 4; ++m)
+#pragma unroll
                 for (int bj = 0; bj < 2; ++bj) {
-                    const unsigned so = uoff + (unsigned)((ai * HALF + m * 16) * D + bj * HALF) * 2u;
-                    const u32x4 b = bld128(rb, voff, so);
+                    const u32x4 b = gv[ai][m][bj];
                     const f32x4 v0 = acc[ai][bj][m][0], v1 = acc[ai][bj][m][1];
                     u32x4 w;
                     w.x = pk2(v0[0] * bflo(b.x), v0[1] * bfhi(b.x)); w.y = pk2(v0[2] * bflo(b.y), v0[3] * bfhi(b.y));
                     w.z = pk2(v1[0] * bflo(b.z), v1[1] * bfhi(b.z)); w.w = pk2(v1[2] * bflo(b.w), v1[3] * bfhi(b.w));
-                    bst128(w, ro, voff, so);
+                    bst128(w, ro, voffo, uoffo + (unsigned)(((bj * 2) * 256 * 64 + (ai * HALF + m * 16) * 64) * 2));
                 }
     }
 };
@@ -207,7 +302,7 @@
                     s += ((v0[0] * v0[0] + v0[1] * v0[1]) + (v0[2] * v0[2] + v0[3] * v0[3])) + ((v1[0] * v1[0] + v1[1] * v1[1]) + (v1[2] * v1[2] + v1[3] * v1[3]));
                     *(u32x4*)(rowp + bj * HALF) = (u32x4){pk2(v0[0], v0[1]), pk2(v0[2], v0[3]), pk2(v1[0], v1[1]), pk2(v1[2], v1[3])};
                 }
-                s += __shfl_xor(s, 16); s += __shfl_xor(s, 32);
+                s = sum_x32(sum_x16(s));
                 if (fq == 0) stats[row * 16 + u.pn * 4 + wc] = s;
             }
     }
@@ -217,18 +312,21 @@
 __device__ __forceinline__ void gemm_phase(LAS unsigned char* lds, const Gemm g, const Sched& S, const Epi& E) {
     const int tid = threadIdx.x, wid = __builtin_amdgcn_readfirstlane(tid >> 6), lane = tid & 63, wr = wid >> 2, wc = wid & 3, fr = lane & 15, fq = lane >> 4;
     const int K = g.K, nt = K / BK;
-    unsigned voffA[2];
-#pragma unroll
-    for (int i = 0; i < 2; ++i) { int R, C; stage_rc(tid * 16 + i * 8192, R, C); voffA[i] = (unsigned)(R * K + C) * 2u; }
-    const size_t kstep = (size_t)(BK * 2);
-    const size_t hstep = (size_t)HALF * K * 2;
+    const int lda = g.a_blocked ? BK : K;
+    unsigned voffA[2], voffB[2];
+#pragma unroll
+    for (int i = 0; i < 2; ++i) { int R, C; stage_rc(tid * 16 + i * 8192, R, C); voffA[i] = (unsigned)(R * lda + C) * 2u; voffB[i] = (unsigned)(R * K + C) * 2u; }
+    const size_t kstep = (size_t)(BK * 2), kstepA = g.a_blocked ? (size_t)(BM * BK * 2) : kstep;
+    const size_t hstep = (size_t)HALF * K * 2, hstepA = (size_t)HALF * lda * 2;
     const size_t tstep = 2 * hstep;
     const unsigned ldsw = (unsigned)wid * 1024u;
     const int aoff = lds_byte(wr * 64 + fr, fq * 8), boff = lds_byte(wc * 32 + fr, fq * 8);
 #define PG8_SA(b, h) (((b) * 2 + (h)) * HTB)
 #define PG8_SB(b, h) ((4 + (b) * 2 + (h)) * HTB)
+#define PG8_STAGE_A(bufoff, gbase) do { _Pragma("unroll") for (int _i = 0; _i < 2; ++_i) \
+        __builtin_amdgcn_global_load_lds((const unsigned*)((const char*)(gbase) + voffA[_i]), (LAS unsigned*)(lds + (bufoff) + ldsw + _i * 8192), 16, 0, 0); } while (0)
 #define PG8_STAGE(bufoff, gbase) do { _Pragma("unroll") for (int _i = 0; _i < 2; ++_i) \
-        __builtin_amdgcn_global_load_lds((const unsigned*)((const char*)(gbase) + voffA[_i]), (LAS unsigned*)(lds + (bufoff) + ldsw + _i * 8192), 16, 0, 0); } while (0)
+        __builtin_amdgcn_global_load_lds((const unsigned*)((const char*)(gbase) + voffB[_i]), (LAS unsigned*)(lds + (bufoff) + ldsw + _i * 8192), 16, 0, 0); } while (0)
 #define PG8_LDA(dst, b, h) do { _Pragma("unroll") for (int m = 0; m < 4; ++m) _Pragma("unroll") for (int k = 0; k < 2; ++k) dst[m][k] = *(const LAS bf16x8*)(lds + PG8_SA(b, h) + aoff + m * 2048 + k * 1024); } while (0)
 #define PG8_LDB(dst, b, h) do { _Pragma("unroll") for (int n = 0; n < 2; ++n) _Pragma("unroll") for (int k = 0; k < 2; ++k) dst[n][k] = *(const LAS bf16x8*)(lds + PG8_SB(b, h) + boff + n * 2048 + k * 1024); } while (0)
 #define PG8_MMA(ai, bj, At, Bt) do { __builtin_amdgcn_s_setprio(1); _Pragma("unroll") for (int m = 0; m < 4; ++m) _Pragma("unroll") for (int n = 0; n < 2; ++n) _Pragma("unroll") for (int k = 0; k < 2; ++k) \
@@ -237,7 +335,7 @@
 #define PG8_WAIT_L(n) asm volatile("s_waitcnt lgkmcnt(" #n ")" ::: "memory")
 #define PG8_BAR __builtin_amdgcn_s_barrier()
 #define PG8_SCHED __builtin_amdgcn_sched_barrier(0)
-    Unit cur, nxt; int ui = 0;
+    Unit cur, nxt; int ui = 0; int acquired = 0, facq = 0, dq = 0;
     if (!S.next(0, cur)) return;
     f32x4 acc[2][2][4][2];
 #pragma unroll
@@ -250,10 +348,10 @@
                 for (int n = 0; n < 2; ++n) acc[a][b][m][n] = (f32x4){0.f, 0.f, 0.f, 0.f};
     bf16x8 At[4][2], B0[2][2], B1[2][2];
     const char* cA = (const char*)g.A + (size_t)cur.pm * tstep; const char* cB = (const char*)g.Bt + (size_t)cur.pn * tstep;
-    PG8_STAGE(PG8_SB(0, 0), cB); PG8_STAGE(PG8_SB(0, 1), cB + hstep); PG8_STAGE(PG8_SA(0, 0), cA); PG8_STAGE(PG8_SA(0, 1), cA + hstep);
+    PG8_STAGE(PG8_SB(0, 0), cB); PG8_STAGE(PG8_SB(0, 1), cB + hstep); PG8_STAGE_A(PG8_SA(0, 0), cA); PG8_STAGE_A(PG8_SA(0, 1), cA + hstepA);
     if (wr == 1) PG8_BAR;
     PG8_WAIT_V(2); PG8_BAR;
-    PG8_STAGE(PG8_SB(1, 0), cB + kstep); PG8_STAGE(PG8_SA(1, 0), cA + kstep); PG8_STAGE(PG8_SB(1, 1), cB + hstep + kstep);
+    PG8_STAGE(PG8_SB(1, 0), cB + kstep); PG8_STAGE_A(PG8_SA(1, 0), cA + kstepA); PG8_STAGE(PG8_SB(1, 1), cB + hstep + kstep);
     PG8_WAIT_V(6); PG8_BAR;
     for (;;) {
         const bool has_next = S.next(ui + 1, nxt);
@@ -263,22 +361,30 @@
         if constexpr (Epi::MID) { if (part == 1) E.mid(acc, cur, wr, wc, fr, fq); }
         for (int t = t_lo; t < t_hi; t += 2) {
             const bool last = (t == nt - 2);
-            const char* a1 = cA + (size_t)(t + 1) * kstep;
-            const char* a2 = last ? nA : cA + (size_t)(t + 2) * kstep; const char* b2 = last ? nB : cB + (size_t)(t + 2) * kstep;
-            const char* a3 = a2 + kstep; const char* b3 = b2 + kstep;
-            PG8_LDB(B0, 0, 0); PG8_LDB(B1, 0, 1); PG8_SCHED; PG8_LDA(At, 0, 0); PG8_STAGE(PG8_SA(1, 1), a1 + hstep);
+            if constexpr (Sched::SLICED) { if (last && has_next) {
+                const int nx_ = nxt.pm >> 5, ng = (nxt.pm & 31) >> 3;
+                if (nx_ == (S.c & 7)) { if (ng > acquired) { S.a_ready(ng); acquired = ng; } }
+                else if (!((facq >> nx_) & 1)) { S.a_ready_x(nx_, ng); facq |= 1 << nx_; }
+            }
+            if (last && ui + 3 >= Sched::NSTAT && tid == 0) dq = (int)__hip_atomic_fetch_add(S.queue, 1u, __ATOMIC_RELAXED, __HIP_MEMORY_SCOPE_AGENT); }
+            const char* a1 = cA + (size_t)(t + 1) * kstepA;
+            const char* a2 = last ? nA : cA + (size_t)(t + 2) * kstepA; const char* b2 = last ? nB : cB + (size_t)(t + 2) * kstep;
+            const char* a3 = a2 + kstepA; const char* b3 = b2 + kstep;
+            PG8_LDB(B0, 0, 0); PG8_LDB(B1, 0, 1); PG8_SCHED; PG8_LDA(At, 0, 0); PG8_STAGE_A(PG8_SA(1, 1), a1 + hstepA);
             PG8_WAIT_V(8); PG8_WAIT_L(0); PG8_BAR; PG8_MMA(0, 0, At, B0); PG8_MMA(0, 1, At, B1); PG8_BAR; PG8_SCHED;
-            PG8_LDA(At, 0, 1); PG8_STAGE(PG8_SB(0, 0), b2); PG8_STAGE(PG8_SB(0, 1), b2 + hstep); PG8_STAGE(PG8_SA(0, 0), a2);
+            PG8_LDA(At, 0, 1); PG8_STAGE(PG8_SB(0, 0), b2); PG8_STAGE(PG8_SB(0, 1), b2 + hstep); PG8_STAGE_A(PG8_SA(0, 0), a2);
             PG8_WAIT_V(8); PG8_WAIT_L(0); PG8_BAR; PG8_MMA(1, 0, At, B0); PG8_MMA(1, 1, At, B1); PG8_BAR; PG8_SCHED;
-            PG8_LDB(B0, 1, 0); PG8_LDB(B1, 1, 1); PG8_SCHED; PG8_LDA(At, 1, 0); PG8_STAGE(PG8_SA(0, 1), a2 + hstep);
+            PG8_LDB(B0, 1, 0); PG8_LDB(B1, 1, 1); PG8_SCHED; PG8_LDA(At, 1, 0); PG8_STAGE_A(PG8_SA(0, 1), a2 + hstepA);
             PG8_WAIT_V(8); PG8_WAIT_L(0); PG8_BAR; PG8_MMA(0, 0, At, B0); PG8_MMA(0, 1, At, B1); PG8_BAR; PG8_SCHED;
-            PG8_LDA(At, 1, 1); PG8_STAGE(PG8_SB(1, 0), b3); PG8_STAGE(PG8_SB(1, 1), b3 + hstep); PG8_STAGE(PG8_SA(1, 0), a3);
+            PG8_LDA(At, 1, 1); PG8_STAGE(PG8_SB(1, 0), b3); PG8_STAGE(PG8_SB(1, 1), b3 + hstep); PG8_STAGE_A(PG8_SA(1, 0), a3);
             PG8_WAIT_V(8); PG8_WAIT_L(0); PG8_BAR; PG8_MMA(1, 0, At, B0); PG8_MMA(1, 1, At, B1); PG8_BAR; PG8_SCHED;
         }
         }
+        if constexpr (Sched::SLICED) { if (ui + 3 >= Sched::NSTAT && tid == 0) S.slot[(ui + 3) & 3] = dq; }
         if (wr == 0) PG8_BAR;
         E(acc, cur, wr, wc, fr, fq);
         if (!has_next) break;
+        if constexpr (Sched::SLICED) S.after_unit(ui, wid, lane);
 #pragma unroll
         for (int a = 0; a < 2; ++a)
 #pragma unroll
@@ -292,9 +398,11 @@
     }
     PG8_WAIT_V(0);
     PG8_BAR;
+    if constexpr (Sched::SLICED) { if (tid == 0) S.nunits[S.c] = (unsigned)(ui + 1); }
 #undef PG8_SA
 #undef PG8_SB
 #undef PG8_STAGE
+#undef PG8_STAGE_A
 #undef PG8_LDA
 #undef PG8_LDB
 #undef PG8_MMA
@@ -507,12 +615,12 @@
         {
             float wv[8]; unsigned whi[4], wlo[4];
 #pragma unroll
-            for (int jj = 0; jj < 8; ++jj) wv[jj] = wg[(8 * hi + jj) * 512 + h * DK + gd];
+            for (int jj = 0; jj < 8; ++jj) wv[jj] = -1.4426950408889634f * wg[(8 * hi + jj) * 512 + h * DK + gd];
 #pragma unroll
             for (int p = 0; p < 4; ++p) { whi[p] = pk2(wv[2 * p], wv[2 * p + 1]); wlo[p] = pk2(wv[2 * p] - bflo(whi[p]), wv[2 * p + 1] - bfhi(whi[p])); }
             Bhi = __builtin_bit_cast(bf16x8, (u32x4){whi[0], whi[1], whi[2], whi[3]}); Blo = __builtin_bit_cast(bf16x8, (u32x4){wlo[0], wlo[1], wlo[2], wlo[3]});
         }
-        const float bias = bg[h * DK + gd];
+        const float bias = -1.4426950408889634f * bg[h * DK + gd];
         u32x4 qreg[4], kreg[4], vreg[8]; f32x4 lrreg[2][2];
         const int qj0 = ptid >> 4, qo = ptid & 15;
         const int prow = ptid >> 4, pc = (ptid & 15) * 16;
@@ -552,34 +660,37 @@
             GLA_LOAD_QK(GLA_CLAMP(n + 1));
             {
                 float base = 0.f;
-#define GLA_GATE_TILE(tj) do { \
+#define GLA_GATE_Z(tj, z) do { \
                     const f32x4 l0 = lrreg[tj][0], l1 = lrreg[tj][1]; \
                     unsigned ah[4], al[4]; \
                     ah[0] = pk2(l0[0], l0[1]); ah[1] = pk2(l0[2], l0[3]); ah[2] = pk2(l1[0], l1[1]); ah[3] = pk2(l1[2], l1[3]); \
                     al[0] = pk2(l0[0] - bflo(ah[0]), l0[1] - bfhi(ah[0])); al[1] = pk2(l0[2] - bflo(ah[1]), l0[3] - bfhi(ah[1])); \
                     al[2] = pk2(l1[0] - bflo(ah[2]), l1[1] - bfhi(ah[2])); al[3] = pk2(l1[2] - bflo(ah[3]), l1[3] - bfhi(ah[3])); \
                     const bf16x8 Ahi = __builtin_bit_cast(bf16x8, (u32x4){ah[0], ah[1], ah[2], ah[3]}), Alo = __builtin_bit_cast(bf16x8, (u32x4){al[0], al[1], al[2], al[3]}); \
-                    f32x16 z; \
                     _Pragma("unroll") for (int r = 0; r < 16; ++r) z[r] = 0.f; \
                     z = MFMA32(Ahi, Bhi, z); z = MFMA32(Ahi, Blo, z); z = MFMA32(Alo, Bhi, z); \
+                } while (0)
+#define GLA_GATE_TILE(tj, z) do { \
                     float e[16], G[4], PG[4]; \
                     _Pragma("unroll") for (int g4 = 0; g4 < 4; ++g4) { \
                         float gv[4]; \
-                        _Pragma("unroll") for (int x = 0; x < 4; ++x) { const float zz = z[4 * g4 + x] + bias; \
-                            gv[x] = (fminf(zz, 0.f) - 0.6931471805599453f * __builtin_amdgcn_logf(1.f + __builtin_amdgcn_exp2f(-1.4426950408889634f * fabsf(zz)))) * 0.0625f; } \
+                        _Pragma("unroll") for (int x = 0; x < 4; ++x) gv[x] = __builtin_amdgcn_logf(1.f + __builtin_amdgcn_exp2f(z[4 * g4 + x] + bias));     \
                         if (dir == 0) { e[4 * g4] = gv[0]; e[4 * g4 + 1] = gv[0] + gv[1]; e[4 * g4 + 2] = e[4 * g4 + 1] + gv[2]; e[4 * g4 + 3] = e[4 * g4 + 2] + gv[3]; G[g4] = e[4 * g4 + 3]; } \
                         else          { e[4 * g4 + 3] = gv[3]; e[4 * g4 + 2] = gv[3] + gv[2]; e[4 * g4 + 1] = e[4 * g4 + 2] + gv[1]; e[4 * g4] = e[4 * g4 + 1] + gv[0]; G[g4] = e[4 * g4]; } \
-                        PG[g4] = __shfl_xor(G[g4], 32); \
+                        PG[g4] = get_x32(G[g4], hi); \
                     } \
                     float pre[4], run = base; \
                     if (dir == 0) { _Pragma("unroll") for (int g4 = 0; g4 < 4; ++g4) { pre[g4] = run + (hi ? PG[g4] : 0.f); run += G[g4] + PG[g4]; } } \
                     else          { _Pragma("unroll") for (int g4 = 3; g4 >= 0; --g4) { pre[g4] = run + (hi ? 0.f : PG[g4]); run += G[g4] + PG[g4]; } } \
                     base = run; \
-                    _Pragma("unroll") for (int r = 0; r < 16; ++r) *(LAS float*)(w_e + (32 * (tj) + 8 * (r >> 2) + (r & 3)) * 512) = (e[r] + pre[r >> 2]) * 1.4426950408889634f; \
+                    _Pragma("unroll") for (int r = 0; r < 16; ++r) *(LAS float*)(w_e + (32 * (tj) + 8 * (r >> 2) + (r & 3)) * 512) = (e[r] + pre[r >> 2]) * -0.0625f; \
                 } while (0)
-                if (dir == 0) { GLA_GATE_TILE(0); GLA_GATE_TILE(1); } else { GLA_GATE_TILE(1); GLA_GATE_TILE(0); }
+                f32x16 z0, z1;
+                GLA_GATE_Z(0, z0); GLA_GATE_Z(1, z1);
+                if (dir == 0) { GLA_GATE_TILE(0, z0); GLA_GATE_TILE(1, z1); } else { GLA_GATE_TILE(1, z1); GLA_GATE_TILE(0, z0); }
 #undef GLA_GATE_TILE
-                if (hi == 0) *(LAS float*)(lds + L_DEC + parP + gd * 4) = __builtin_amdgcn_exp2f(1.4426950408889634f * base);
+#undef GLA_GATE_Z
+                if (hi == 0) *(LAS float*)(lds + L_DEC + parP + gd * 4) = __builtin_amdgcn_exp2f(-0.0625f * base);
             }
             if (n >= 0) GLA_STORE_V();
 
@@ -621,15 +732,15 @@
                 u32x4 oo[2][2], rr4[2][2];
                 const int c = dir ? (31 - n) : (n - 1);
                 const bf16_t* ob_ = (dir ? X.OF : X.OB) + ((size_t)b * T + (size_t)c * CH) * D + h * DV;
-                bf16_t* rb2_ = X.A2 + ((size_t)b * T + (size_t)c * CH) * (2 * D) + D + h * DV;
-                const unsigned lo_o = (unsigned)(prow * D + pc), lo_r = (unsigned)(prow * (2 * D) + pc);
-#define GLA_ROWLOAD(slot_, sub_) do { const bf16_t* po_ = ob_ + (lo_o + (unsigned)(16 * (sub_) * D)); const bf16_t* pr_ = rb2_ + (lo_r + (unsigned)(16 * (sub_) * 2 * D)); \
+                bf16_t* rb2_ = X.A2 + a2_off(b * T + c * CH, D + h * DV);
+                const unsigned lo_o = (unsigned)(prow * D + pc), lo_r = (unsigned)(prow * 64 + (pc & 63) + (pc >> 6) * (256 * 64));
+#define GLA_ROWLOAD(slot_, sub_) do { const bf16_t* po_ = ob_ + (lo_o + (unsigned)(16 * (sub_) * D)); const bf16_t* pr_ = rb2_ + (lo_r + (unsigned)(16 * (sub_) * 64)); \
                     oo[slot_][0] = *(const u32x4*)(po_); oo[slot_][1] = *(const u32x4*)(po_ + 8); rr4[slot_][0] = *(const u32x4*)(pr_); rr4[slot_][1] = *(const u32x4*)(pr_ + 8); } while (0)
                 GLA_ROWLOAD(0, 0); GLA_ROWLOAD(1, 1);
                 LBAR();
 #pragma unroll
                 for (int sub = 0; sub < 4; ++sub) {
-                    bf16_t* py = rb2_ + (lo_r + (unsigned)(16 * sub * 2 * D));
+                    bf16_t* py = rb2_ + (lo_r + (unsigned)(16 * sub * 64));
                     float v[16]; float ss = 0.f;
 #pragma unroll
                     for (int q = 0; q < 2; ++q) {
@@ -641,8 +752,8 @@
                     if (sub < 2) GLA_ROWLOAD(sub & 1, sub + 2);
 #pragma unroll
                     for (int e2 = 0; e2 < 16; ++e2) ss += v[e2] * v[e2];
-                    ss += __shfl_xor(ss, 1); ss += __shfl_xor(ss, 2); ss += __shfl_xor(ss, 4); ss += __shfl_xor(ss, 8);
-                    const float rstd = 1.0f / sqrtf(ss * (1.f / DV) + EPS);
+                    ss = row16_sum(ss);
+                    const float rstd = __builtin_amdgcn_rsqf(ss * (1.f / DV) + EPS);
 #pragma unroll
                     for (int q = 0; q < 2; ++q) {
                         const f32x4 g0 = *(const LAS f32x4*)(r_gn + 32 * q), g1 = *(const LAS f32x4*)(r_gn + 32 * q + 16);
@@ -671,7 +782,7 @@
 }
 
 constexpr int NWAVES = 8, LDS_BYTES = 162304, MISC_OFF = 162048, CONV_STG = 131072, CONV_STG_WAVE = 2304;
-constexpr size_t WS_CTL = 0, CTL_BYTES = 16384;
+constexpr size_t WS_CTL = 0, CTL_BYTES = 32768;
 struct Args { const float* in[14]; float* out; unsigned char* ws; int ph_lo, ph_hi; };
 struct Frame {
     LAS unsigned char* lds; int tid, lane, wave, G, vcu;
@@ -680,9 +791,7 @@
 };
 __device__ __forceinline__ int deal_row(int k, int gw, int NGW) { return k * NGW + ((gw + 488 * k) & (NGW - 1)); }
 __device__ __forceinline__ float wave_sum(float v) {
-#pragma unroll
-    for (int o = 1; o < 64; o <<= 1) v += __shfl_xor(v, o);
-    return v;
+    return sum_x32(sum_x16(row16_sum(v)));
 }
 __device__ __forceinline__ int win_src_col(int r) {
     const int pn = r >> 8, s = r & 255, bj = s >> 7, wc = (s >> 5) & 3, n = (s >> 4) & 1, fq = (s >> 2) & 3, e = s & 3;
@@ -789,7 +898,8 @@
     }
 }
 __device__ __forceinline__ void p0_prologue(Frame& F) {
-    if (blockIdx.x < META_ITEMS) p0_meta(F, (int)blockIdx.x);
+    const bool meta_first = (((int)blockIdx.x >> 3) & 1) == 0;
+    if (meta_first && blockIdx.x < META_ITEMS) p0_meta(F, (int)blockIdx.x);
     LAS float* scr = (LAS float*)(F.lds + F.wave * 16384);
     const int gw = F.vcu * NWAVES + F.wave, NGW = F.G * NWAVES;
     bf16_t* Wt_in = (bf16_t*)(F.ws + WS_WIN); bf16_t* Wt_mg = (bf16_t*)(F.ws + WS_WMG); bf16_t* Wt_out = (bf16_t*)(F.ws + WS_WOUT);
@@ -810,8 +920,9 @@
     f32x4 gp[4];
 #pragma unroll
     for (int q = 0; q < 4; ++q) gp[q] = *(const f32x4*)(F.g_pre + 4 * F.lane + 256 * q);
-    for (int k = 0; k < M / NGW; k += 2) {
-        const int m = deal_row(k, gw, NGW), m2 = deal_row(k + 1, gw, NGW);
+    for (int k = 0; k < M / 4 / NGW; k += 2) {
+        const int r1 = deal_row(k, gw, NGW), r2 = deal_row(k + 1, gw, NGW);
+        const int m = (r1 >> 11) * 8192 + (r1 & 2047), m2 = (r2 >> 11) * 8192 + (r2 & 2047);
         const float* xr = F.x + (size_t)m * D + 4 * F.lane; const float* xr2 = F.x + (size_t)m2 * D + 4 * F.lane;
         f32x4 v[4], w[4]; float s = 0.f, s2 = 0.f;
 #pragma unroll
@@ -819,13 +930,14 @@
 #pragma unroll
         for (int q = 0; q < 4; ++q) { s += (v[q][0] * v[q][0] + v[q][1] * v[q][1]) + (v[q][2] * v[q][2] + v[q][3] * v[q][3]); s2 += (w[q][0] * w[q][0] + w[q][1] * w[q][1]) + (w[q][2] * w[q][2] + w[q][3] * w[q][3]); }
         const float ms = wave_sum(s) * (1.f / D) + EPS, ms2 = wave_sum(s2) * (1.f / D) + EPS;
-        const float rstd = 1.0f / sqrtf(ms), rstd2 = 1.0f / sqrtf(ms2);
-        if (F.lane == 0) { rmsx[m] = sqrtf(ms); rmsx[m2] = sqrtf(ms2); }
+        const float rstd = __builtin_amdgcn_rsqf(ms), rstd2 = __builtin_amdgcn_rsqf(ms2);
+        if (F.lane == 0) { rmsx[m] = ms * rstd; rmsx[m2] = ms2 * rstd2; }
         bf16_t* ur = U + (size_t)m * D + 4 * F.lane; bf16_t* ur2 = U + (size_t)m2 * D + 4 * F.lane;
 #pragma unroll
         for (int q = 0; q < 4; ++q) { const f32x4 y = v[q] * rstd * gp[q], y2 = w[q] * rstd2 * gp[q];
             *(u32x2*)(ur + 256 * q) = (u32x2){pk2(y[0], y[1]), pk2(y[2], y[3])}; *(u32x2*)(ur2 + 256 * q) = (u32x2){pk2(y2[0], y2[1]), pk2(y2[2], y2[3])}; }
     }
+    if (!meta_first && blockIdx.x < META_ITEMS) { __syncthreads(); p0_meta(F, (int)blockIdx.x); }
 }
 __device__ __forceinline__ void conv_fixup(Frame& F) {
     const int gw = F.vcu * NWAVES + F.wave, NGW = F.G * NWAVES;
@@ -837,7 +949,7 @@
 #pragma unroll
         for (int half = 0; half < 2; ++half) {
             const int c0 = half * 512 + 8 * F.lane;
-            const u32x4 yq = *(const u32x4*)(A2 + (size_t)t * (2 * D) + c0);
+            const u32x4 yq = *(const u32x4*)(A2 + a2_off(t, c0));
             const u32x4 gq = *(const u32x4*)(SG + ((size_t)run * 2 + (first ? 0 : 1)) * D + c0);
             float pn_[8];
             if (first ? (tl != 0) : (tl != T - 1)) {
@@ -852,7 +964,7 @@
             float y[8];
 #pragma unroll
             for (int e = 0; e < 8; ++e) y[e] = yv[e] + gg[e] * F.conv_w[(first ? 0 : 2 * D) + c0 + e] * pn_[e];
-            *(u32x4*)(A2 + (size_t)t * (2 * D) + c0) = (u32x4){pk2(y[0], y[1]), pk2(y[2], y[3]), pk2(y[4], y[5]), pk2(y[6], y[7])};
+            *(u32x4*)(A2 + a2_off(t, c0)) = (u32x4){pk2(y[0], y[1]), pk2(y[2], y[3]), pk2(y[4], y[5]), pk2(y[6], y[7])};
         }
     }
 }
@@ -868,7 +980,7 @@
         const int m = deal_row(k, gw, NGW);
         const f32x4 s0 = *(const f32x4*)(stats + (size_t)m * 16), s1 = *(const f32x4*)(stats + (size_t)m * 16 + 4), s2 = *(const f32x4*)(stats + (size_t)m * 16 + 8), s3 = *(const f32x4*)(stats + (size_t)m * 16 + 12);
         const float ss = ((s0[0] + s0[1]) + (s0[2] + s0[3])) + ((s1[0] + s1[1]) + (s1[2] + s1[3])) + ((s2[0] + s2[1]) + (s2[2] + s2[3])) + ((s3[0] + s3[1]) + (s3[2] + s3[3]));
-        const float rstd = 1.0f / sqrtf(ss * (1.f / D) + EPS), rx = rmsx[m];
+        const float rstd = __builtin_amdgcn_rsqf(ss * (1.f / D) + EPS), rx = rmsx[m];
         float* orow = F.out + (size_t)m * D + 8 * F.lane; const bf16_t* rr = raw + (size_t)m * D + 8 * F.lane; const bf16_t* ur = U + (size_t)m * D + 8 * F.lane;
 #pragma unroll
         for (int hf = 0; hf < 2; ++hf) {
@@ -895,18 +1007,18 @@
     if (F.tid < 16) ((volatile LAS unsigned*)(F.lds + MISC_OFF))[F.tid] = 0u;
     __syncthreads();
     const XcdBarrier xbar = xcd_barrier_post((unsigned*)(args.ws + WS_CTL), (volatile LAS unsigned*)(F.lds + MISC_OFF));
-#define SEAM(k) do { if (IN(k) && IN((k) + 1)) { if ((k) == 0) grid.sync(); else xcd_barrier(xbar); } } while (0)
+#define SEAM(k) do { if (IN(k) && IN((k) + 1)) { if ((k) == 0 && hi > 64) grid.sync(); else xcd_barrier(xbar); } } while (0)
     unsigned char* ws = args.ws; unsigned char* dob = (unsigned char*)args.out;
     if (IN(0)) { p0_prologue(F); }
     SEAM(0);
     if (IN(1)) {
         if (blockIdx.x < META_JOBS) meta_reduce(F, (int)blockIdx.x);
-        pg8::Gemm g{(const bf16_t*)(ws + WS_U), (const bf16_t*)(ws + WS_WIN), M, NSLOT, D}; pg8::StaticOrder S; S.init(M, NSLOT, F.G, (int)blockIdx.x);
+        pg8::Gemm g{(const bf16_t*)(ws + WS_U), (const bf16_t*)(ws + WS_WIN), M, NSLOT, D, 0}; pg8::SlicedOrder S; S.init(M, NSLOT, F.G, (int)blockIdx.x); S.x = F.x; S.g_pre = F.g_pre; S.U = (bf16_t*)(ws + WS_U); S.rmsx = (float*)(ws + WS_RMS); S.ready = (unsigned*)(ws + WS_CTL) + 4096; S.queue = (unsigned*)(ws + WS_CTL) + 8000; S.nunits = (unsigned*)(ws + WS_CTL) + 7000; S.slot = (volatile LAS int*)(F.lds + MISC_OFF + 160);
         for (int i = F.tid; i < NWAVES * CONV_STG_WAVE / 4; i += NWAVES * 64) ((LAS unsigned*)(F.lds + CONV_STG))[i] = 0u;
         __syncthreads();
         pg8::EpiProj E{(bf16_t*)(ws + WS_SIDEP), (bf16_t*)(ws + WS_SIDEG), (bf16_t*)(ws + WS_A2), (bf16_t*)(dob + DO_Q), (bf16_t*)(dob + DO_K), (bf16_t*)(ws + WS_V), (bf16_t*)(ws + WS_SA), (bf16_t*)(ws + WS_SB), (float*)(ws + WS_LR),
                        F.conv_w, F.lds + CONV_STG + F.wave * CONV_STG_WAVE};
-        pg8::gemm_phase<pg8::EpiProj, pg8::StaticOrder>(F.lds, g, S, E);
+        pg8::gemm_phase<pg8::EpiProj, pg8::SlicedOrder>(F.lds, g, S, E);
     }
     SEAM(1);
     if (IN(2)) {
@@ -914,17 +1026,20 @@
         gla::Tensors X{(const bf16_t*)(dob + DO_Q), (const bf16_t*)(dob + DO_K), (const bf16_t*)(ws + WS_V), (const float*)(ws + WS_LR),
                        (const bf16_t*)(ws + WS_META + META_K), (const bf16_t*)(ws + WS_META + META_V), (const float*)(ws + WS_META + META_LR),
                        F.wgf, F.bgf, F.wgb, F.bgb, (bf16_t*)(dob + DO_OF), (bf16_t*)(ws + WS_OB), (bf16_t*)(ws + WS_A2), F.gn};
-        { const int u = (int)blockIdx.x; gla::unit(F.lds, X, u >> 3, (u >> 1) & 3, u & 1, xbar); }
+        { const int u = (int)blockIdx.x;
+          const unsigned* nu = (const unsigned*)(ws + WS_CTL) + 7000; const unsigned mine = nu[u], other = nu[u ^ 1];
+          const int dir = (IN(1) && mine != other) ? (mine > other ? 0 : 1) : (u & 1);
+          gla::unit(F.lds, X, u >> 3, (u >> 1) & 3, dir, xbar); }
     }
     SEAM(2);
     if (IN(4)) {
-        pg8::Gemm g{(const bf16_t*)(ws + WS_A2), (const bf16_t*)(ws + WS_WMG), M, D, 2 * D}; pg8::StaticOrder S; S.init(M, D, F.G, (int)blockIdx.x);
+        pg8::Gemm g{(const bf16_t*)(ws + WS_A2), (const bf16_t*)(ws + WS_WMG), M, D, 2 * D, 1}; pg8::StaticOrder S; S.init(M, D, F.G, (int)blockIdx.x);
         pg8::EpiMerge E{(const bf16_t*)(ws + WS_SA), (const bf16_t*)(ws + WS_SB), (bf16_t*)(ws + WS_MERGED)};
         pg8::gemm_phase<pg8::EpiMerge, pg8::StaticOrder>(F.lds, g, S, E);
     }
     SEAM(4);
     if (IN(5)) {
-        pg8::Gemm g{(const bf16_t*)(ws + WS_MERGED), (const bf16_t*)(ws + WS_WOUT), M, D, D}; pg8::StaticOrder S; S.init(M, D, F.G, (int)blockIdx.x);
+        pg8::Gemm g{(const bf16_t*)(ws + WS_MERGED), (const bf16_t*)(ws + WS_WOUT), M, D, D, 1}; pg8::StaticOrder S; S.init(M, D, F.G, (int)blockIdx.x); S.rev = 1;
         pg8::EpiOut E{(bf16_t*)(ws + WS_RAW), (float*)(ws + WS_STATS)};
         pg8::gemm_phase<pg8::EpiOut, pg8::StaticOrder>(F.lds, g, S, E);
     }
```

New measurement: 1.835 ms. 3.9% less time.
